# Performance work log

Hardware: AMD Instinct MI355X
Metric: run time of the kernel (lower is better)

## Reference

```python
"""One inference step of a 1-layer hybrid streaming encoder (chunk-causal, CHUNK = 64).

Layer: h += W_out( sig(g_A) * W_oA(attnA * silu(zA)) + sig(g_B) * W_oB(ssmB * silu(zB)) ),
where all of q,k,v,zA,u,zB,g_A,g_B come from ONE combined projection of RMSNorm(h);
then h += sigmoid(h W_pg) * (p W_pp) (per-layer input embedding); final RMSNorm.
  mixer A: sliding-window GQA (window 128 rounded to whole chunks: own chunk + 2 previous
           chunks), learned per-head attention sinks, partial rotary (first 16 of 64 dims,
           theta 500000), banded 64-query blocks.
  mixer B: S5-style diagonal complex SSM, 32 groups of 16 channels, each group drives one
           64-dim complex state (ZOH, per-group step), lax.associative_scan over positions,
           y = Re(C h) + D u, then half-GLU: z = gelu(y); z * sigmoid(z W_glu).

Inputs:
  x_prompt (BATCH, SEQ, D_MODEL), x_sample (DEC_BATCH, DEC_SEQ, D_MODEL)
  p_prompt (DEPTH, BATCH, SEQ, 256), p_sample (DEPTH, DEC_BATCH, DEC_SEQ, 256)
  cache_attn_k / cache_attn_v (DEPTH, DEC_BATCH, WINDOW, N_KV_HEADS, HEAD_DIM)  rotated keys / values
      of positions PAST_LEN-WINDOW .. PAST_LEN-1
  state_ssm_re / state_ssm_im (DEPTH, DEC_BATCH, SSM_GROUPS, SSM_STATE)  carried complex state
Outputs (tuple):
  y_prompt (BATCH, SEQ, D_MODEL), y_sample (DEC_BATCH, DEC_SEQ, D_MODEL),
  new_k_prompt, new_v_prompt (DEPTH, BATCH, WINDOW, N_KV_HEADS, HEAD_DIM)      last WINDOW rows
  new_ssm_re_prompt, new_ssm_im_prompt (DEPTH, BATCH, SSM_GROUPS, SSM_STATE)  final states
  new_k_sample, new_v_sample (DEPTH, DEC_BATCH, WINDOW, N_KV_HEADS, HEAD_DIM) updated rolling buffer
  new_ssm_re_sample, new_ssm_im_sample (DEPTH, DEC_BATCH, SSM_GROUPS, SSM_STATE)
"""
import math
import jax, jax.numpy as jnp
from jax import lax

D_MODEL = 1024
BATCH = 8
SEQ = 2048
DEPTH = 1
DEC_BATCH = 8
DEC_SEQ = 64
PAST_LEN = 1024

CHUNK = 64
WINDOW = 128
WIN_CHUNKS = WINDOW // CHUNK
N_HEADS = 8
N_KV_HEADS = 2
HEAD_DIM = 64
Q_PER_KV = N_HEADS // N_KV_HEADS
ATTN_WIDTH = N_HEADS * HEAD_DIM
KV_WIDTH = N_KV_HEADS * HEAD_DIM
ROT_DIM = HEAD_DIM // 4
ROPE_THETA = 500000.0
SSM_WIDTH = D_MODEL // 2
SSM_GROUP = 16
SSM_GROUPS = SSM_WIDTH // SSM_GROUP
SSM_STATE = 64
PLE_DIM = 256
N_BRANCH = 2
IN_WIDTH = 2 * ATTN_WIDTH + 2 * KV_WIDTH + 2 * SSM_WIDTH + N_BRANCH * D_MODEL
EPS = 1e-6


def rmsnorm(x, gain):
    xf = x.astype(jnp.float32)
    y = xf * lax.rsqrt(jnp.mean(xf * xf, axis=-1, keepdims=True) + EPS) * gain.astype(jnp.float32)
    return y.astype(x.dtype)


def rope_partial(x, pos):
    half = ROT_DIM // 2
    inv = jnp.power(ROPE_THETA, -jnp.arange(half, dtype=jnp.float32) * 2.0 / ROT_DIM)
    ang = pos.astype(jnp.float32)[:, None] * inv[None, :]
    cos = jnp.cos(ang)[None, :, None, :]
    sin = jnp.sin(ang)[None, :, None, :]
    xf = x.astype(jnp.float32)
    x1, x2, rest = xf[..., :half], xf[..., half:ROT_DIM], xf[..., ROT_DIM:]
    out = jnp.concatenate([x1 * cos - x2 * sin, x2 * cos + x1 * sin, rest], axis=-1)
    return out.astype(x.dtype)


def sink_attention(q, k, v, valid, sinks):
    f32 = jnp.float32
    s = jnp.einsum('bnqhgd,bnkhd->bnhgqk', q.astype(f32), k.astype(f32)) * (HEAD_DIM ** -0.5)
    if valid is not None:
        s = jnp.where(valid[None, :, None, None, None, :], s, -jnp.inf)
    sink = sinks.astype(f32).reshape(N_KV_HEADS, Q_PER_KV)[None, None, :, :, None, None]
    m = jnp.maximum(jnp.max(s, axis=-1, keepdims=True), sink)
    e = jnp.exp(s - m)
    w = e / (jnp.sum(e, axis=-1, keepdims=True) + jnp.exp(sink - m))
    o = jnp.einsum('bnhgqk,bnkhd->bnqhgd', w, v.astype(f32))
    return o.astype(q.dtype)


def prompt_attention(q, k, v, sinks):
    b, t = q.shape[0], q.shape[1]
    nc = t // CHUNK
    pad = WIN_CHUNKS * CHUNK
    qc = q.reshape(b, nc, CHUNK, N_KV_HEADS, Q_PER_KV, HEAD_DIM)

    def band(x):
        xp = jnp.pad(x, ((0, 0), (pad, 0), (0, 0), (0, 0)))
        xc = xp.reshape(b, nc + WIN_CHUNKS, CHUNK, N_KV_HEADS, HEAD_DIM)
        return jnp.concatenate([xc[:, j:j + nc] for j in range(WIN_CHUNKS + 1)], axis=2)

    key_pos = (jnp.arange(nc)[:, None] - WIN_CHUNKS) * CHUNK + jnp.arange((WIN_CHUNKS + 1) * CHUNK)[None, :]
    o = sink_attention(qc, band(k), band(v), key_pos >= 0, sinks)
    return o.reshape(b, t, ATTN_WIDTH), k[:, -WINDOW:], v[:, -WINDOW:]


def sample_attention(q, k, v, cache_k, cache_v, sinks):
    b, s = q.shape[0], q.shape[1]
    kk = jnp.concatenate([cache_k.astype(k.dtype), k], axis=1)
    vv = jnp.concatenate([cache_v.astype(v.dtype), v], axis=1)
    qs = q.reshape(b, 1, s, N_KV_HEADS, Q_PER_KV, HEAD_DIM)
    o = sink_attention(qs, kk[:, None], vv[:, None], None, sinks)
    return o.reshape(b, s, ATTN_WIDTH), kk[:, -WINDOW:], vv[:, -WINDOW:]


def ssm_branch(u, h0_re, h0_im, a_re, a_im, log_dt, b_re, b_im, c_re, c_im, d_skip, w_glu):
    f32 = jnp.float32
    bsz, t, _ = u.shape
    lam = lax.complex(a_re.astype(f32), a_im.astype(f32))
    dt = jnp.exp(log_dt.astype(f32))[:, None]
    a_bar = jnp.exp(lam * dt)
    bmat = lax.complex(b_re.astype(f32), b_im.astype(f32))
    b_bar = ((a_bar - 1.0) / lam)[..., None] * bmat
    cmat = lax.complex(c_re.astype(f32), c_im.astype(f32))
    uf = u.astype(f32)
    ug = uf.reshape(bsz, t, SSM_GROUPS, SSM_GROUP).astype(jnp.complex64)
    bu = jnp.einsum('gpc,btgc->btgp', b_bar, ug)
    if h0_re is not None:
        h0 = lax.complex(h0_re.astype(f32), h0_im.astype(f32))
        bu = bu.at[:, 0].add(a_bar[None] * h0)
    a_seq = jnp.broadcast_to(a_bar, bu.shape)

    def combine(left, right):
        a1, b1 = left
        a2, b2 = right
        return a1 * a2, a2 * b1 + b2

    _, h = lax.associative_scan(combine, (a_seq, bu), axis=1)
    y = jnp.einsum('gcp,btgp->btgc', cmat, h).real.reshape(bsz, t, SSM_WIDTH)
    y = y + d_skip.astype(f32) * uf
    z = jax.nn.gelu(y)
    z = z * jax.nn.sigmoid(z @ w_glu.astype(f32))
    h_last = h[:, -1]
    return z.astype(u.dtype), h_last.real, h_last.imag


def trunk_layer(h, p, pos, attend, h0_re, h0_im, norm_gain, w_in, w_o_attn,
                ssm_a_re, ssm_a_im, ssm_log_dt, ssm_b_re, ssm_b_im, ssm_c_re, ssm_c_im,
                ssm_d, ssm_w_glu, w_o_ssm, w_out, w_ple_gate, w_ple_proj):
    b, t, _ = h.shape
    xn = rmsnorm(h, norm_gain)
    z = xn @ w_in
    o0 = ATTN_WIDTH
    o1 = o0 + KV_WIDTH
    o2 = o1 + KV_WIDTH
    o3 = o2 + ATTN_WIDTH
    o4 = o3 + SSM_WIDTH
    o5 = o4 + SSM_WIDTH
    o6 = o5 + D_MODEL
    q = rope_partial(z[..., :o0].reshape(b, t, N_HEADS, HEAD_DIM), pos)
    k = rope_partial(z[..., o0:o1].reshape(b, t, N_KV_HEADS, HEAD_DIM), pos)
    v = z[..., o1:o2].reshape(b, t, N_KV_HEADS, HEAD_DIM)
    z_attn = z[..., o2:o3]
    u = z[..., o3:o4]
    z_ssm = z[..., o4:o5]
    g_attn = z[..., o5:o6]
    g_ssm = z[..., o6:]

    attn, k_state, v_state = attend(q, k, v)
    ssm, s_re, s_im = ssm_branch(u, h0_re, h0_im, ssm_a_re, ssm_a_im, ssm_log_dt, ssm_b_re,
                                 ssm_b_im, ssm_c_re, ssm_c_im, ssm_d, ssm_w_glu)
    ya = (attn * jax.nn.silu(z_attn)) @ w_o_attn
    ys = (ssm * jax.nn.silu(z_ssm)) @ w_o_ssm
    merged = jax.nn.sigmoid(g_attn) * ya + jax.nn.sigmoid(g_ssm) * ys
    h = h + merged @ w_out
    h = h + jax.nn.sigmoid(h @ w_ple_gate) * (p @ w_ple_proj)
    return h, k_state, v_state, s_re, s_im


def setup_inputs(seed: int = 0) -> dict:
    key = jax.random.key(seed)
    ks = jax.random.split(key, 32)
    nrm = jax.random.normal
    f32 = jnp.float32
    d = {}
    d["x_prompt"] = nrm(ks[0], (BATCH, SEQ, D_MODEL), f32)
    d["x_sample"] = nrm(ks[1], (DEC_BATCH, DEC_SEQ, D_MODEL), f32)
    d["p_prompt"] = nrm(ks[2], (DEPTH, BATCH, SEQ, PLE_DIM), f32)
    d["p_sample"] = nrm(ks[3], (DEPTH, DEC_BATCH, DEC_SEQ, PLE_DIM), f32)
    d["cache_attn_k"] = nrm(ks[4], (DEPTH, DEC_BATCH, WINDOW, N_KV_HEADS, HEAD_DIM), f32)
    d["cache_attn_v"] = nrm(ks[5], (DEPTH, DEC_BATCH, WINDOW, N_KV_HEADS, HEAD_DIM), f32)
    d["state_ssm_re"] = 0.1 * nrm(ks[6], (DEPTH, DEC_BATCH, SSM_GROUPS, SSM_STATE), f32)
    d["state_ssm_im"] = 0.1 * nrm(ks[7], (DEPTH, DEC_BATCH, SSM_GROUPS, SSM_STATE), f32)
    d["norm_gain"] = 1.0 + 0.02 * nrm(ks[8], (DEPTH, D_MODEL), f32)
    d["w_in"] = nrm(ks[9], (DEPTH, D_MODEL, IN_WIDTH), f32) * D_MODEL ** -0.5
    d["attn_sinks"] = 0.5 * nrm(ks[10], (DEPTH, N_HEADS), f32)
    d["w_o_attn"] = nrm(ks[11], (DEPTH, ATTN_WIDTH, D_MODEL), f32) * ATTN_WIDTH ** -0.5
    d["ssm_a_re"] = -0.5 + 0.01 * nrm(ks[12], (DEPTH, SSM_GROUPS, SSM_STATE), f32)
    d["ssm_a_im"] = (math.pi * jnp.arange(SSM_STATE, dtype=f32))[None, None, :] + 0.01 * nrm(ks[13], (DEPTH, SSM_GROUPS, SSM_STATE), f32)
    d["ssm_log_dt"] = jax.random.uniform(ks[14], (DEPTH, SSM_GROUPS), f32, math.log(1e-3), math.log(1e-1))
    d["ssm_b_re"] = nrm(ks[15], (DEPTH, SSM_GROUPS, SSM_STATE, SSM_GROUP), f32) * (2 * SSM_GROUP) ** -0.5
    d["ssm_b_im"] = nrm(ks[16], (DEPTH, SSM_GROUPS, SSM_STATE, SSM_GROUP), f32) * (2 * SSM_GROUP) ** -0.5
    d["ssm_c_re"] = nrm(ks[17], (DEPTH, SSM_GROUPS, SSM_GROUP, SSM_STATE), f32) * SSM_STATE ** -0.5
    d["ssm_c_im"] = nrm(ks[18], (DEPTH, SSM_GROUPS, SSM_GROUP, SSM_STATE), f32) * SSM_STATE ** -0.5
    d["ssm_d"] = nrm(ks[19], (DEPTH, SSM_WIDTH), f32)
    d["ssm_w_glu"] = nrm(ks[20], (DEPTH, SSM_WIDTH, SSM_WIDTH), f32) * SSM_WIDTH ** -0.5
    d["w_o_ssm"] = nrm(ks[21], (DEPTH, SSM_WIDTH, D_MODEL), f32) * SSM_WIDTH ** -0.5
    d["w_out"] = nrm(ks[22], (DEPTH, D_MODEL, D_MODEL), f32) * D_MODEL ** -0.5
    d["w_ple_gate"] = nrm(ks[23], (DEPTH, D_MODEL, D_MODEL), f32) * D_MODEL ** -0.5
    d["w_ple_proj"] = nrm(ks[24], (DEPTH, PLE_DIM, D_MODEL), f32) * PLE_DIM ** -0.5
    d["final_norm_gain"] = 1.0 + 0.02 * nrm(ks[25], (D_MODEL,), f32)
    return d


def reference(x_prompt, x_sample, p_prompt, p_sample, cache_attn_k, cache_attn_v,
              state_ssm_re, state_ssm_im, norm_gain, w_in, attn_sinks, w_o_attn,
              ssm_a_re, ssm_a_im, ssm_log_dt, ssm_b_re, ssm_b_im, ssm_c_re, ssm_c_im,
              ssm_d, ssm_w_glu, w_o_ssm, w_out, w_ple_gate, w_ple_proj, final_norm_gain):
    pos_p = jnp.arange(x_prompt.shape[1])
    pos_s = PAST_LEN + jnp.arange(x_sample.shape[1])
    h_p, h_s = x_prompt, x_sample
    kp_l, vp_l, rp_l, ip_l, ks_l, vs_l, rs_l, is_l = [], [], [], [], [], [], [], []
    for i in range(DEPTH):
        lw = (norm_gain[i], w_in[i], w_o_attn[i], ssm_a_re[i], ssm_a_im[i], ssm_log_dt[i],
              ssm_b_re[i], ssm_b_im[i], ssm_c_re[i], ssm_c_im[i], ssm_d[i], ssm_w_glu[i],
              w_o_ssm[i], w_out[i], w_ple_gate[i], w_ple_proj[i])
        sinks = attn_sinks[i]
        ck, cv = cache_attn_k[i], cache_attn_v[i]
        h_p, kp, vp, rp, ip = trunk_layer(
            h_p, p_prompt[i], pos_p,
            lambda q, k, v: prompt_attention(q, k, v, sinks),
            None, None, *lw)
        h_s, ks_, vs_, rs_, is_ = trunk_layer(
            h_s, p_sample[i], pos_s,
            lambda q, k, v: sample_attention(q, k, v, ck, cv, sinks),
            state_ssm_re[i], state_ssm_im[i], *lw)
        kp_l.append(kp); vp_l.append(vp); rp_l.append(rp); ip_l.append(ip)
        ks_l.append(ks_); vs_l.append(vs_); rs_l.append(rs_); is_l.append(is_)
    y_prompt = rmsnorm(h_p, final_norm_gain)
    y_sample = rmsnorm(h_s, final_norm_gain)
    new_k_prompt = jnp.stack(kp_l)
    new_v_prompt = jnp.stack(vp_l)
    new_ssm_re_prompt = jnp.stack(rp_l)
    new_ssm_im_prompt = jnp.stack(ip_l)
    new_k_sample = jnp.stack(ks_l)
    new_v_sample = jnp.stack(vs_l)
    new_ssm_re_sample = jnp.stack(rs_l)
    new_ssm_im_sample = jnp.stack(is_l)
    return (y_prompt, y_sample, new_k_prompt, new_v_prompt, new_ssm_re_prompt, new_ssm_im_prompt,
            new_k_sample, new_v_sample, new_ssm_re_sample, new_ssm_im_sample)
```

## Files before the change

### kernel.hip

```cpp
#include <hip/hip_runtime.h>
#include <cstdio>
#include <cstdint>

typedef float f32x2_t __attribute__((ext_vector_type(2)));
typedef __bf16 bf16x2_t __attribute__((ext_vector_type(2)));
__device__ __forceinline__ unsigned cvtpk_s(float lo, float hi) { f32x2_t v = {lo, hi}; bf16x2_t b = __builtin_convertvector(v, bf16x2_t); return __builtin_bit_cast(unsigned, b); }
__device__ __forceinline__ float bf_lo(unsigned w) { return __uint_as_float(w << 16); }
__device__ __forceinline__ float bf_hi(unsigned w) { return __uint_as_float(w & 0xffff0000u); }
__device__ __forceinline__ float fast_exp(float x) { return __builtin_amdgcn_exp2f(x * 1.4426950408889634f); }
__device__ __forceinline__ float sigmoid_f(float x) { return __builtin_amdgcn_rcpf(1.0f + fast_exp(-x)); }
__device__ __forceinline__ float silu_f(float x) { return x * sigmoid_f(x); }
__device__ __forceinline__ float gelu_tanh_f(float x) { const float u = 1.5957691216057308f * (x + 0.044715f * x * x * x); return x * sigmoid_f(u); }

constexpr int DM = 1024, SEQ = 2048, NB = 8, DSEQ = 64, MP = NB * SEQ  , MS = NB * DSEQ  , M = MP + MS  ;
constexpr int INW = 4352, PLE = 256, PAST = 1024;
constexpr float EPS = 1e-6f;
constexpr size_t OFF_Y = 0, OFF_KP = (size_t)M * DM, OFF_VP = OFF_KP + 131072, OFF_SRP = OFF_VP + 131072, OFF_SIP = OFF_SRP + 16384,
                 OFF_KS = OFF_SIP + 16384, OFF_VS = OFF_KS + 131072, OFF_SRS = OFF_VS + 131072, OFF_SIS = OFF_SRS + 16384, OUT_TOTAL = OFF_SIS + 16384;

constexpr size_t MiB = 1u << 20;
constexpr size_t WS_CTL = 0, CTL_ZERO_BYTES = 1 * MiB;
constexpr size_t WS_WIN = 2 * MiB;
constexpr size_t WS_WST = 11 * MiB;
constexpr size_t WS_WGLU = 13 * MiB;
constexpr size_t WS_WOUT = 14 * MiB;
constexpr size_t WS_WPG = 16 * MiB;
constexpr size_t WS_WPP = 18 * MiB;
constexpr size_t WS_ROPE = 19 * MiB;
constexpr size_t WS_SSMB = 19 * MiB + 256 * 1024;
constexpr size_t WS_SSMC = 19 * MiB + 512 * 1024;
constexpr size_t WS_APOW = 19 * MiB + 768 * 1024;
constexpr size_t WS_SLOC = 20 * MiB;
constexpr size_t WS_SSQ = 24 * MiB;
constexpr size_t WS_XN = 32 * MiB;
constexpr size_t WS_P = 66 * MiB;
constexpr size_t WS_Q = 75 * MiB;
constexpr size_t WS_K = 92 * MiB;
constexpr size_t WS_V = 97 * MiB;
constexpr size_t WS_ZA = 102 * MiB;
constexpr size_t WS_U = 119 * MiB;
constexpr size_t WS_ZS = 136 * MiB;
constexpr size_t WS_GA = 153 * MiB;
constexpr size_t WS_GS = 186 * MiB;
constexpr size_t WS_AST = 219 * MiB;
constexpr size_t WS_END = 252 * MiB;
static_assert(WS_XN + (size_t)M * 1024 * 2 <= WS_P && WS_P + (size_t)M * 256 * 2 <= WS_Q && WS_Q + (size_t)M * 512 * 2 <= WS_K && WS_K + (size_t)M * 128 * 2 <= WS_V && WS_V + (size_t)M * 128 * 2 <= WS_ZA &&
              WS_ZA + (size_t)M * 512 * 2 <= WS_U && WS_U + (size_t)M * 512 * 2 <= WS_ZS && WS_ZS + (size_t)M * 512 * 2 <= WS_GA && WS_GA + (size_t)M * 1024 * 2 <= WS_GS && WS_GS + (size_t)M * 1024 * 2 <= WS_AST &&
              WS_AST + (size_t)2 * M * 512 * 2 <= WS_END && WS_WIN + (size_t)INW * 1024 * 2 <= WS_WST && WS_SSQ + (size_t)M * 16 * 4 <= WS_XN, "d_ws map");
constexpr int CW_TMO = 0, CW_BAR = 4096;

namespace pg8 {
#define PG8_LAS __attribute__((address_space(3)))
typedef unsigned short bf16_t;
typedef short bf16x8 __attribute__((ext_vector_type(8)));
typedef float f32x4 __attribute__((ext_vector_type(4)));
typedef unsigned u32x4 __attribute__((ext_vector_type(4)));
constexpr int BM = 256, BK = 64, HALF = 128, HTB = HALF * BK * 2  , STAGE_BYTES = 8 * HTB, NXCD = 8, WGM = 8;

__host__ __device__ __forceinline__ int lds_byte(int r, int c) { const int st = (r >> 4) * 2 + (c >> 5), rr = r & 15, cc = c & 31, ob = rr * 64 + cc * 2; return st * 1024 + (ob ^ (((ob >> 9) & 1) << 5)); }
__host__ __device__ __forceinline__ void stage_rc(int b, int& R, int& C) { const int st = b / 1024, sb = b % 1024, swz = sb ^ (((sb >> 9) & 1) << 5); R = (st >> 1) * 16 + swz / 64; C = (st & 1) * 32 + (swz % 64) / 2; }
__host__ __device__ __forceinline__ int perm32(int rho) { const int n = rho >> 4, i = rho & 15; return 8 * (i >> 2) + 4 * n + (i & 3); }

struct Unit { int pm, pn; };
struct Gemm { const bf16_t* A; const bf16_t* Bt; int M, N, K; };

struct StaticOrder {
    int nM, nN, nwg, G, c;
    __host__ __device__ void init(int M, int N, int G_, int c_) { nM = M / BM; nN = N / BM; nwg = nM * nN; G = G_; c = c_; }
    __host__ __device__ bool next(int i, Unit& u) const {
        const long L = (long)i * G + c; if (L >= nwg) return false;
        int wgid = (int)L; { const int q = nwg / NXCD, r = nwg % NXCD, xcd = wgid % NXCD, off = wgid / NXCD; wgid = (xcd < r ? xcd * (q + 1) : r * (q + 1) + (xcd - r) * q) + off; }
        const int nig = WGM * nN, gid = wgid / nig, fm = gid * WGM, gsz = (nM - fm) < WGM ? (nM - fm) : WGM;
        u.pm = fm + ((wgid % nig) % gsz); u.pn = (wgid % nig) / gsz; return true;
    }
    __device__ __forceinline__ void a_ready(const Unit&) const {}
    __device__ __forceinline__ void done(const Unit&) const {}
};


struct PairOrder {
    StaticOrder base; int dM, dN;
    __host__ __device__ bool next(int i, Unit& u) const { if (!base.next(i >> 1, u)) return false; if (i & 1) { u.pm += dM; u.pn += dN; } return true; }
    __device__ __forceinline__ void a_ready(const Unit&) const {}
    __device__ __forceinline__ void done(const Unit&) const {}
};

__device__ __forceinline__ u32x4 pack8(const f32x4 a, const f32x4 b) { u32x4 w; w.x = cvtpk_s(a[0], a[1]); w.y = cvtpk_s(a[2], a[3]); w.z = cvtpk_s(b[0], b[1]); w.w = cvtpk_s(b[2], b[3]); return w; }
__device__ __forceinline__ void unpack8(const u32x4 w, f32x4& a, f32x4& b) { a[0] = bf_lo(w.x); a[1] = bf_hi(w.x); a[2] = bf_lo(w.y); a[3] = bf_hi(w.y); b[0] = bf_lo(w.z); b[1] = bf_hi(w.z); b[2] = bf_lo(w.w); b[3] = bf_hi(w.w); }

struct EpiIn {
    static constexpr bool PERM = true, AFTER_DRAIN = false, CHAIN = false;
    unsigned char* ws; float* out;
    __device__ __forceinline__ void operator()(f32x4 (&acc)[2][2][4][2], const Unit& u, int wr, int wc, int fr, int fq) const {
        bf16_t* const Q = (bf16_t*)(ws + WS_Q); bf16_t* const Kb = (bf16_t*)(ws + WS_K); bf16_t* const Vb = (bf16_t*)(ws + WS_V); bf16_t* const ZA = (bf16_t*)(ws + WS_ZA);
        bf16_t* const U = (bf16_t*)(ws + WS_U); bf16_t* const ZS = (bf16_t*)(ws + WS_ZS); bf16_t* const GA = (bf16_t*)(ws + WS_GA); bf16_t* const GS = (bf16_t*)(ws + WS_GS);
        const float* const rope = (const float*)(ws + WS_ROPE);
        const int pn = u.pn;
        const int rowb = u.pm * BM + wr * 64 + fr;
        const int cw = wc * 32 + 8 * fq;
        bf16_t* dst; int ld, cbase, mode;
        if (pn < 2)       { dst = Q;  ld = 512;  cbase = pn * 256;        mode = 3; }
        else if (pn == 2) { dst = Kb; ld = 128;  cbase = 0;               mode = 4; }
        else if (pn < 5)  { dst = ZA; ld = 512;  cbase = (pn - 3) * 256;  mode = 1; }
        else if (pn < 7)  { dst = U;  ld = 512;  cbase = (pn - 5) * 256;  mode = 0; }
        else if (pn < 9)  { dst = ZS; ld = 512;  cbase = (pn - 7) * 256;  mode = 1; }
        else if (pn < 13) { dst = GA; ld = 1024; cbase = (pn - 9) * 256;  mode = 2; }
        else              { dst = GS; ld = 1024; cbase = (pn - 13) * 256; mode = 2; }
        const bool ropew = ((wc & 1) == 0);
#pragma unroll
        for (int ai = 0; ai < 2; ++ai)
#pragma unroll
            for (int m = 0; m < 4; ++m) {
                const int row = rowb + ai * HALF + m * 16;
                const int pos = row < MP ? (row & (SEQ - 1)) : PAST + ((row - MP) & (DSEQ - 1));
#pragma unroll
                for (int bj = 0; bj < 2; ++bj) {
                    f32x4 v0 = acc[ai][bj][m][0], v1 = acc[ai][bj][m][1];
                    if (mode == 1) {
#pragma unroll
                        for (int j = 0; j < 4; ++j) { v0[j] = silu_f(v0[j]); v1[j] = silu_f(v1[j]); }
                    } else if (mode == 2) {
#pragma unroll
                        for (int j = 0; j < 4; ++j) { v0[j] = sigmoid_f(v0[j]); v1[j] = sigmoid_f(v1[j]); }
                    } else if (mode == 3 || (mode == 4 && bj == 0)) {
                        if (ropew) {
                            f32x4 p0, p1;
#pragma unroll
                            for (int j = 0; j < 4; ++j) { p0[j] = __shfl_xor(v0[j], 16); p1[j] = __shfl_xor(v1[j], 16); }
                            if (fq < 2) {
                                const f32x4* cs = (const f32x4*)(rope + (size_t)pos * 16);
                                const f32x4 c01 = cs[0], c23 = cs[1], c45 = cs[2], c67 = cs[3];
                                const float sg = fq == 0 ? -1.f : 1.f;
                                v0[0] = v0[0] * c01[0] + sg * p0[0] * c01[1]; v0[1] = v0[1] * c01[2] + sg * p0[1] * c01[3];
                                v0[2] = v0[2] * c23[0] + sg * p0[2] * c23[1]; v0[3] = v0[3] * c23[2] + sg * p0[3] * c23[3];
                                v1[0] = v1[0] * c45[0] + sg * p1[0] * c45[1]; v1[1] = v1[1] * c45[2] + sg * p1[1] * c45[3];
                                v1[2] = v1[2] * c67[0] + sg * p1[2] * c67[1]; v1[3] = v1[3] * c67[2] + sg * p1[3] * c67[3];
                            }
                        }
                    }
                    if (mode == 4) {
                        bf16_t* d2 = bj == 0 ? Kb : Vb;
                        *(u32x4*)(d2 + (size_t)row * 128 + cw) = pack8(v0, v1);
                        float* w = nullptr;
                        if (u.pm >= MP / BM) { const int rs = row - MP; w = out + (bj == 0 ? OFF_KS : OFF_VS) + ((size_t)((rs >> 6) * 128 + 64 + (rs & 63))) * 128 + cw; }
                        else if ((u.pm & 7) == 7 && ai == 1) { const int t = row & (SEQ - 1); w = out + (bj == 0 ? OFF_KP : OFF_VP) + ((size_t)((row >> 11) * 128 + (t - (SEQ - 128)))) * 128 + cw; }
                        if (w) { *(f32x4*)w = v0; *(f32x4*)(w + 4) = v1; }
                    } else {
                        *(u32x4*)(dst + (size_t)row * ld + cbase + bj * HALF + cw) = pack8(v0, v1);
                    }
                }
            }
    }
};

struct EpiMerge {
    static constexpr bool PERM = true, AFTER_DRAIN = false, CHAIN = true;
    unsigned char* ws;
    static constexpr int nMt = M / BM;
    __device__ __forceinline__ void operator()(f32x4 (&acc)[2][2][4][2], const Unit& u, int wr, int wc, int fr, int fq) const {
        const bf16_t* const GA = (const bf16_t*)(ws + WS_GA); const bf16_t* const GS = (const bf16_t*)(ws + WS_GS); bf16_t* const MG = (bf16_t*)(ws + WS_XN);
        const bool second = u.pn >= 4;
        const int pm = second ? u.pm - nMt : u.pm, pn = second ? u.pn - 4 : u.pn;
        const int rowb = pm * BM + wr * 64 + fr, colb = pn * BM + wc * 32 + 8 * fq;
#pragma unroll
        for (int ai = 0; ai < 2; ++ai)
#pragma unroll
            for (int m = 0; m < 4; ++m) {
                const size_t ro = (size_t)(rowb + ai * HALF + m * 16) * DM + colb;
#pragma unroll
                for (int bj = 0; bj < 2; ++bj) {
                    f32x4 s0, s1; unpack8(*(const u32x4*)(GS + ro + bj * HALF), s0, s1);
                    if (!second) {
                        f32x4 a0, a1; unpack8(*(const u32x4*)(GA + ro + bj * HALF), a0, a1);
#pragma unroll
                        for (int j = 0; j < 4; ++j) { acc[ai][bj][m][0][j] *= a0[j] * __builtin_amdgcn_rcpf(s0[j]); acc[ai][bj][m][1][j] *= a1[j] * __builtin_amdgcn_rcpf(s1[j]); }
                    } else {
                        *(u32x4*)(MG + ro + bj * HALF) = pack8(acc[ai][bj][m][0] * s0, acc[ai][bj][m][1] * s1);
                    }
                }
                asm volatile("" ::: "memory");
            }
    }
};

struct EpiH1 {
    static constexpr bool PERM = true, AFTER_DRAIN = false, CHAIN = false;
    const float *xp, *xs; float* out; unsigned char* ws;
    __device__ __forceinline__ void operator()(f32x4 (&acc)[2][2][4][2], const Unit& u, int wr, int wc, int fr, int fq) const {
        bf16_t* const H1B = (bf16_t*)(ws + WS_GA);
        const int rowb = u.pm * BM + wr * 64 + fr, colb = u.pn * BM + wc * 32 + 8 * fq;
        const float* xb = u.pm < MP / BM ? xp : xs - (size_t)MP * DM;
#pragma unroll
        for (int ai = 0; ai < 2; ++ai)
#pragma unroll
            for (int m = 0; m < 4; ++m) {
                const size_t ro = (size_t)(rowb + ai * HALF + m * 16) * DM + colb;
#pragma unroll
                for (int bj = 0; bj < 2; ++bj) {
                    const f32x4 h0 = *(const f32x4*)(xb + ro + bj * HALF) + acc[ai][bj][m][0], h1 = *(const f32x4*)(xb + ro + bj * HALF + 4) + acc[ai][bj][m][1];
                    *(f32x4*)(out + ro + bj * HALF) = h0; *(f32x4*)(out + ro + bj * HALF + 4) = h1;
                    *(u32x4*)(H1B + ro + bj * HALF) = pack8(h0, h1);
                }
                asm volatile("" ::: "memory");
            }
    }
};

struct EpiPP {
    static constexpr bool PERM = true, AFTER_DRAIN = false, CHAIN = false;
    unsigned char* ws;
    __device__ __forceinline__ void operator()(f32x4 (&acc)[2][2][4][2], const Unit& u, int wr, int wc, int fr, int fq) const {
        bf16_t* const PP = (bf16_t*)(ws + WS_GS);
        const int rowb = u.pm * BM + wr * 64 + fr, colb = u.pn * BM + wc * 32 + 8 * fq;
#pragma unroll
        for (int ai = 0; ai < 2; ++ai)
#pragma unroll
            for (int m = 0; m < 4; ++m) {
                const size_t ro = (size_t)(rowb + ai * HALF + m * 16) * DM + colb;
#pragma unroll
                for (int bj = 0; bj < 2; ++bj) *(u32x4*)(PP + ro + bj * HALF) = pack8(acc[ai][bj][m][0], acc[ai][bj][m][1]);
            }
    }
};

struct EpiH2 {
    static constexpr bool PERM = true, AFTER_DRAIN = false, CHAIN = false;
    float* out; unsigned char* ws;
    __device__ __forceinline__ void operator()(f32x4 (&acc)[2][2][4][2], const Unit& u, int wr, int wc, int fr, int fq) const {
        const bf16_t* const PP = (const bf16_t*)(ws + WS_GS); float* const ssq = (float*)(ws + WS_SSQ);
        const int rowb = u.pm * BM + wr * 64 + fr, colb = u.pn * BM + wc * 32 + 8 * fq;
#pragma unroll
        for (int ai = 0; ai < 2; ++ai)
#pragma unroll
            for (int m = 0; m < 4; ++m) {
                const int row = rowb + ai * HALF + m * 16;
                const size_t ro = (size_t)row * DM + colb;
                float sq = 0.f;
#pragma unroll
                for (int bj = 0; bj < 2; ++bj) {
                    f32x4 p0, p1; unpack8(*(const u32x4*)(PP + ro + bj * HALF), p0, p1);
                    f32x4 h0 = *(const f32x4*)(out + ro + bj * HALF), h1 = *(const f32x4*)(out + ro + bj * HALF + 4);
#pragma unroll
                    for (int j = 0; j < 4; ++j) { h0[j] += sigmoid_f(acc[ai][bj][m][0][j]) * p0[j]; h1[j] += sigmoid_f(acc[ai][bj][m][1][j]) * p1[j]; sq += h0[j] * h0[j] + h1[j] * h1[j]; }
                    *(f32x4*)(out + ro + bj * HALF) = h0; *(f32x4*)(out + ro + bj * HALF + 4) = h1;
                }
                sq += __shfl_xor(sq, 16); sq += __shfl_xor(sq, 32);
                if (fq == 0) ssq[(size_t)row * 16 + u.pn * 4 + wc] = sq;
                asm volatile("" ::: "memory");
            }
    }
};

template <class Epi, class Sched, bool ALIGN_EPI = false, bool SP2 = false>
__device__ __forceinline__ void gemm_phase(PG8_LAS unsigned char* lds, const Gemm g, const Sched& S, const Epi& E) {
    int tid = threadIdx.x; asm volatile("" : "+v"(tid));
    const int wid = __builtin_amdgcn_readfirstlane(tid >> 6), lane = tid & 63, wr = wid >> 2, wc = wid & 3, fr = lane & 15, fq = lane >> 4;
    int K = g.K; asm volatile("" : "+s"(K));
    const int nt = K / BK;
    unsigned voffA[2], voffB[2];
#pragma unroll
    for (int i = 0; i < 2; ++i) { int R, C; stage_rc(tid * 16 + i * 8192, R, C); const int Rb = Epi::PERM ? ((R & ~31) + perm32(R & 31)) : R;
        voffA[i] = (unsigned)(R * K + C) * 2u; voffB[i] = (unsigned)(Rb * K + C) * 2u; }
    const size_t kstep = (size_t)(BK * 2);
    const size_t hstep = (size_t)HALF * K * 2;
    const size_t tstep = 2 * hstep;
    const unsigned ldsw = (unsigned)wid * 1024u;
    const int aoff = lds_byte(wr * 64 + fr, fq * 8), boff = lds_byte(wc * 32 + fr, fq * 8);
#define PG8_SA(b, h) (((b) * 2 + (h)) * HTB)
#define PG8_SB(b, h) ((4 + (b) * 2 + (h)) * HTB)
#define PG8_STAGE(bufoff, gbase, voff) do { _Pragma("unroll") for (int _i = 0; _i < 2; ++_i) \
        __builtin_amdgcn_global_load_lds((const unsigned*)((const char*)(gbase) + (voff)[_i]), (PG8_LAS unsigned*)(lds + (bufoff) + ldsw + _i * 8192), 16, 0, 0); } while (0)
#define PG8_LDA(dst, b, h) do { _Pragma("unroll") for (int m = 0; m < 4; ++m) _Pragma("unroll") for (int k = 0; k < 2; ++k) dst[m][k] = *(const PG8_LAS bf16x8*)(lds + PG8_SA(b, h) + aoff + m * 2048 + k * 1024); } while (0)
#define PG8_LDB(dst, b, h) do { _Pragma("unroll") for (int n = 0; n < 2; ++n) _Pragma("unroll") for (int k = 0; k < 2; ++k) dst[n][k] = *(const PG8_LAS bf16x8*)(lds + PG8_SB(b, h) + boff + n * 2048 + k * 1024); } while (0)
#define PG8_MMA(ai, bj, At, Bt) do { __builtin_amdgcn_s_setprio(1); _Pragma("unroll") for (int m = 0; m < 4; ++m) _Pragma("unroll") for (int n = 0; n < 2; ++n) _Pragma("unroll") for (int k = 0; k < 2; ++k) \
        acc[ai][bj][m][n] = __builtin_amdgcn_mfma_f32_16x16x32_bf16(Bt[n][k], At[m][k], acc[ai][bj][m][n], 0, 0, 0); __builtin_amdgcn_s_setprio(0); } while (0)
#define PG8_WAIT_V(n) asm volatile("s_waitcnt vmcnt(" #n ")" ::: "memory")
#define PG8_WAIT_L(n) asm volatile("s_waitcnt lgkmcnt(" #n ")" ::: "memory")
#define PG8_BAR __builtin_amdgcn_s_barrier()
#define PG8_SCHED __builtin_amdgcn_sched_barrier(0)
    Unit cur, nxt; int ui = 0;
    if (!S.next(0, cur)) return;
    f32x4 acc[2][2][4][2];
#pragma unroll
    for (int a = 0; a < 2; ++a)
#pragma unroll
        for (int b = 0; b < 2; ++b)
#pragma unroll
            for (int m = 0; m < 4; ++m)
#pragma unroll
                for (int n = 0; n < 2; ++n) acc[a][b][m][n] = (f32x4){0.f, 0.f, 0.f, 0.f};
    bf16x8 At[4][2], B0[2][2], B1[2][2];
    const char* cA = (const char*)g.A + (size_t)cur.pm * tstep; const char* cB = (const char*)g.Bt + (size_t)cur.pn * tstep;
    S.a_ready(cur);
    if constexpr (SP2) {
        PG8_STAGE(PG8_SB(0, 0), cB, voffB); PG8_STAGE(PG8_SB(0, 1), cB + hstep, voffB); PG8_STAGE(PG8_SA(0, 0), cA, voffA); PG8_STAGE(PG8_SA(0, 1), cA + hstep, voffA);
        if (wr == 1) PG8_BAR;
        PG8_WAIT_V(2); PG8_BAR;
        PG8_STAGE(PG8_SB(1, 0), cB + kstep, voffB); PG8_STAGE(PG8_SA(1, 0), cA + kstep, voffA); PG8_STAGE(PG8_SB(1, 1), cB + hstep + kstep, voffB);
        PG8_WAIT_V(6); PG8_BAR;
    } else {
        PG8_STAGE(PG8_SB(0, 0), cB, voffB); PG8_STAGE(PG8_SA(0, 0), cA, voffA); PG8_STAGE(PG8_SB(0, 1), cB + hstep, voffB); PG8_STAGE(PG8_SA(0, 1), cA + hstep, voffA);
        if (wr == 1) PG8_BAR;
        PG8_WAIT_V(4); PG8_BAR;
        PG8_STAGE(PG8_SB(1, 0), cB + kstep, voffB); PG8_STAGE(PG8_SA(1, 0), cA + kstep, voffA); PG8_STAGE(PG8_SB(1, 1), cB + hstep + kstep, voffB);
        PG8_WAIT_V(6); PG8_BAR;
    }
    for (;;) {
        const bool has_next = S.next(ui + 1, nxt);
        const char* nA = has_next ? (const char*)g.A + (size_t)nxt.pm * tstep : cA; const char* nB = has_next ? (const char*)g.Bt + (size_t)nxt.pn * tstep : cB;
        for (int t = 0; t < nt; t += 2) {
            const bool last = (t == nt - 2);
            const char* a1 = cA + (size_t)(t + 1) * kstep;
            const char* a2 = last ? nA : cA + (size_t)(t + 2) * kstep; const char* b2 = last ? nB : cB + (size_t)(t + 2) * kstep;
            const char* a3 = a2 + kstep; const char* b3 = b2 + kstep;
            if (last && has_next) S.a_ready(nxt);
            if constexpr (SP2) {
            PG8_LDB(B0, 0, 0); PG8_LDB(B1, 0, 1); PG8_SCHED; PG8_LDA(At, 0, 0); PG8_STAGE(PG8_SA(1, 1), a1 + hstep, voffA);
            PG8_WAIT_V(8); PG8_WAIT_L(0); PG8_BAR; PG8_MMA(0, 0, At, B0); PG8_MMA(0, 1, At, B1); PG8_BAR; PG8_SCHED;
            PG8_LDA(At, 0, 1); PG8_STAGE(PG8_SB(0, 0), b2, voffB); PG8_STAGE(PG8_SB(0, 1), b2 + hstep, voffB); PG8_STAGE(PG8_SA(0, 0), a2, voffA);
            PG8_WAIT_V(8); PG8_WAIT_L(0); PG8_BAR; PG8_MMA(1, 0, At, B0); PG8_MMA(1, 1, At, B1); PG8_BAR; PG8_SCHED;
            PG8_LDB(B0, 1, 0); PG8_LDB(B1, 1, 1); PG8_SCHED; PG8_LDA(At, 1, 0); PG8_STAGE(PG8_SA(0, 1), a2 + hstep, voffA);
            PG8_WAIT_V(8); PG8_WAIT_L(0); PG8_BAR; PG8_MMA(0, 0, At, B0); PG8_MMA(0, 1, At, B1); PG8_BAR; PG8_SCHED;
            PG8_LDA(At, 1, 1); PG8_STAGE(PG8_SB(1, 0), b3, voffB); PG8_STAGE(PG8_SB(1, 1), b3 + hstep, voffB); PG8_STAGE(PG8_SA(1, 0), a3, voffA);
            PG8_WAIT_V(8); PG8_WAIT_L(0); PG8_BAR; PG8_MMA(1, 0, At, B0); PG8_MMA(1, 1, At, B1); PG8_BAR; PG8_SCHED;
            } else {
            PG8_LDB(B0, 0, 0); PG8_SCHED; PG8_LDA(At, 0, 0); PG8_STAGE(PG8_SA(1, 1), a1 + hstep, voffA);
            PG8_WAIT_L(8); PG8_BAR; PG8_WAIT_L(0); PG8_MMA(0, 0, At, B0); PG8_BAR; PG8_SCHED;
            PG8_LDB(B1, 0, 1); PG8_STAGE(PG8_SB(0, 0), b2, voffB);
            PG8_BAR; PG8_WAIT_L(0); PG8_MMA(0, 1, At, B1); PG8_BAR;
            PG8_LDA(At, 0, 1); PG8_STAGE(PG8_SA(0, 0), a2, voffA);
            PG8_BAR; PG8_WAIT_L(0); PG8_MMA(1, 0, At, B0); PG8_BAR; PG8_SCHED;
            PG8_STAGE(PG8_SB(0, 1), b2 + hstep, voffB);
            PG8_WAIT_V(6); PG8_BAR; PG8_MMA(1, 1, At, B1); PG8_BAR;
            PG8_LDB(B0, 1, 0); PG8_SCHED; PG8_LDA(At, 1, 0); PG8_STAGE(PG8_SA(0, 1), a2 + hstep, voffA);
            PG8_WAIT_L(8); PG8_BAR; PG8_WAIT_L(0); PG8_MMA(0, 0, At, B0); PG8_BAR; PG8_SCHED;
            PG8_LDB(B1, 1, 1); PG8_STAGE(PG8_SB(1, 0), b3, voffB);
            PG8_BAR; PG8_WAIT_L(0); PG8_MMA(0, 1, At, B1); PG8_BAR;
            PG8_LDA(At, 1, 1); PG8_STAGE(PG8_SA(1, 0), a3, voffA);
            PG8_BAR; PG8_WAIT_L(0); PG8_MMA(1, 0, At, B0); PG8_BAR; PG8_SCHED;
            PG8_STAGE(PG8_SB(1, 1), b3 + hstep, voffB);
            PG8_WAIT_V(6); PG8_BAR; PG8_MMA(1, 1, At, B1); PG8_BAR;
            }
        }
        if constexpr (ALIGN_EPI) { if (wr == 0) PG8_BAR; }
        if constexpr (!Epi::AFTER_DRAIN) { E(acc, cur, wr, wc, fr, fq); S.done(cur); }
        if (!has_next) break;
        if (!(Epi::CHAIN && (ui & 1) == 0)) {
#pragma unroll
        for (int a = 0; a < 2; ++a)
#pragma unroll
            for (int b = 0; b < 2; ++b)
#pragma unroll
                for (int m = 0; m < 4; ++m)
#pragma unroll
                    for (int n = 0; n < 2; ++n) acc[a][b][m][n] = (f32x4){0.f, 0.f, 0.f, 0.f};
        }
        cur = nxt; cA = nA; cB = nB; ++ui;
        if constexpr (ALIGN_EPI) { if (wr == 1) PG8_BAR; }
    }
    PG8_WAIT_V(0);
    if constexpr (!ALIGN_EPI) { if (wr == 0) PG8_BAR; }
    PG8_BAR;
    if constexpr (Epi::AFTER_DRAIN) { E.fused(acc, cur, wr, wc, fr, fq, lds, wid, lane); S.done(cur); }
#undef PG8_SA
#undef PG8_SB
#undef PG8_STAGE
#undef PG8_LDA
#undef PG8_LDB
#undef PG8_MMA
#undef PG8_WAIT_V
#undef PG8_WAIT_L
#undef PG8_BAR
#undef PG8_SCHED
}
}


constexpr int NWAVES = 8;
#ifndef MK_N_LAUNCHES
#define MK_N_LAUNCHES 1
#endif
constexpr int N_PHASES = 8;
constexpr int N_LAUNCHES = MK_N_LAUNCHES;

constexpr int RING_BYTES = 131072;
constexpr int KL_STRIDE = 144, VT_STRIDE = 400;
constexpr int LDS_KL = 0, LDS_VT = 192 * KL_STRIDE;
constexpr int ZL_STRIDE = 1040, HL_STRIDE = 272;
constexpr int LDS_ZL = 0, LDS_HL = 64 * ZL_STRIDE  , HL_WAVE = 32 * HL_STRIDE  , LDS_HP = LDS_HL + NWAVES * HL_WAVE  , LDS_P3_END = LDS_HP + 16384  ;
constexpr int MISC_OFF = LDS_P3_END;
constexpr int LDS_BYTES = 153600;
static_assert(MISC_OFF + 512 <= LDS_BYTES && LDS_VT + 64 * VT_STRIDE <= RING_BYTES, "LDS map");

#define GAS __attribute__((address_space(1)))
#define LAS __attribute__((address_space(3)))
typedef unsigned short bf16;
typedef unsigned v4u __attribute__((ext_vector_type(4)));
typedef unsigned v2u __attribute__((ext_vector_type(2)));
typedef float f32x4 __attribute__((ext_vector_type(4)));
typedef float f32x16 __attribute__((ext_vector_type(16)));
typedef short bf16x8 __attribute__((ext_vector_type(8)));
typedef GAS unsigned gu32;
#define RLX_AGENT __ATOMIC_RELAXED, __HIP_MEMORY_SCOPE_AGENT
#define LDS_WAIT() asm volatile("s_waitcnt lgkmcnt(0)" ::: "memory")
#define VM_WAIT() asm volatile("s_waitcnt vmcnt(0)" ::: "memory")
__device__ __forceinline__ unsigned pk2(float lo, float hi) { return cvtpk_s(lo, hi); }
__device__ __forceinline__ bf16 f2bf(float f) { return (bf16)(cvtpk_s(f, 0.f) & 0xffffu); }

#define XB_TMO      128
#define XB_XCNT(j)  (256  + 64 * (j))
#define XB_XSUB(j)  (1280 + 64 * (j))
#define XB_XGEN(j)  (2304 + 64 * (j))
#define XB_TOP      3328
#define XB_TOPGEN   3392
#define XCD_BAR_WORDS 3456
#define XB_SPIN_CAP (1u << 18)

__device__ __forceinline__ unsigned xb_ld(unsigned* p)              { return __hip_atomic_load(p, __ATOMIC_RELAXED, __HIP_MEMORY_SCOPE_AGENT); }
__device__ __forceinline__ unsigned xb_add(unsigned* p, unsigned v) { return __hip_atomic_fetch_add(p, v, __ATOMIC_RELAXED, __HIP_MEMORY_SCOPE_AGENT); }
__device__ __forceinline__ unsigned xb_xcc_id() { return (unsigned)__builtin_amdgcn_s_getreg((3 << 11) | 20) & 0xFu; }
#define XB_SPIN(cond, bar) do { unsigned _sp = 0; while (cond) { __builtin_amdgcn_s_sleep(1); \
    if ((++_sp & 255u) == 0u) { if (xb_ld(&(bar)[XB_TMO])) break; if (_sp > XB_SPIN_CAP) { atomicAdd(&(bar)[XB_TMO], 1u); break; } } } } while (0)

struct XcdBarrier { unsigned* bar; unsigned x; volatile LAS unsigned* st; };

__device__ __forceinline__ XcdBarrier xcd_barrier_post(unsigned* bar, volatile LAS unsigned* st) {
    XcdBarrier b; b.bar = bar; b.x = xb_xcc_id(); b.st = st;
    if (threadIdx.x == 0) (void)xb_add(&bar[XB_XCNT(b.x)], 1u);
    return b;
}
__device__ __forceinline__ void xcd_barrier_complete(unsigned* bar, unsigned x, unsigned& nloc, unsigned& nx) {
    const unsigned G = gridDim.x * gridDim.y * gridDim.z;
    unsigned sum, cnt, mine, sp = 0u;
    for (;;) {
        sum = 0u; cnt = 0u; mine = 0u;
#pragma unroll
        for (unsigned j = 0; j < 16; ++j) { const unsigned c = xb_ld(&bar[XB_XCNT(j)]); sum += c; cnt += (c > 0u) ? 1u : 0u; mine = (j == x) ? c : mine; }
        if (sum == G) break;
        __builtin_amdgcn_s_sleep(1);
        if ((++sp & 255u) == 0u) { if (xb_ld(&bar[XB_TMO])) break; if (sp > XB_SPIN_CAP) { atomicAdd(&bar[XB_TMO], 1u); break; } }
    }
    nloc = mine > 0u ? mine : 1u; nx = cnt > 0u ? cnt : 1u;
}
__device__ __forceinline__ void xcd_barrier(const XcdBarrier& b) {
    asm volatile("s_waitcnt vmcnt(0)" ::: "memory");
    __syncthreads();
    if (threadIdx.x == 0) {
        unsigned* bar = b.bar;
        __builtin_amdgcn_s_waitcnt(0);
        unsigned nloc = b.st[0], nx = b.st[1];
        if (nloc == 0u) { xcd_barrier_complete(bar, b.x, nloc, nx); b.st[0] = nloc; b.st[1] = nx; }
        const unsigned old = xb_add(&bar[XB_XSUB(b.x)], 1u);
        const unsigned gen = old / nloc;
        if (old + 1u == (gen + 1u) * nloc) {
            __builtin_amdgcn_fence(__ATOMIC_RELEASE, "agent");
            asm volatile("s_waitcnt vmcnt(0)" ::: "memory");
            const unsigned og = xb_add(&bar[XB_TOP], 1u);
            const unsigned tg = og / nx;
            if (og + 1u == (tg + 1u) * nx) xb_add(&bar[XB_TOPGEN], 1u);
            else XB_SPIN(xb_ld(&bar[XB_TOPGEN]) == tg, bar);
            __builtin_amdgcn_fence(__ATOMIC_ACQUIRE, "agent");
            xb_add(&bar[XB_XGEN(b.x)], 1u);
            asm volatile("s_waitcnt vmcnt(0)" ::: "memory");
        } else {
            XB_SPIN(xb_ld(&bar[XB_XGEN(b.x)]) == gen, bar);
            __builtin_amdgcn_fence(__ATOMIC_ACQUIRE, "agent");
            asm volatile("s_waitcnt vmcnt(0)" ::: "memory");
        }
    }
    __syncthreads();
}

struct Args {
    const float *x_prompt, *x_sample, *p_prompt, *p_sample, *cache_k, *cache_v, *st_re, *st_im, *norm_gain, *w_in, *sinks, *w_o_attn,
                *a_re, *a_im, *log_dt, *b_re, *b_im, *c_re, *c_im, *ssm_d, *w_glu, *w_o_ssm, *w_out, *w_pg, *w_pp, *fgain;
    float* out; unsigned char* ws; int ph_lo, ph_hi;
};
typedef const __attribute__((address_space(4))) Args* AP;
__device__ __forceinline__ AP args_ptr() { AP p = (AP)__builtin_amdgcn_kernarg_segment_ptr(); asm volatile("" : "+s"(p)); return p; }

__device__ __forceinline__ float wave_sum(float v) {
#pragma unroll
    for (int o = 1; o < 64; o <<= 1) v += __shfl_xor(v, o);
    return v;
}
__device__ __forceinline__ void p0_transpose_item(const float* W, int K, int N, bf16* WT, int row_off, LAS float* scr, int item, int lane) {
    const int nblk = N / 32, kb = item / nblk, nb = item % nblk, k0 = 64 * kb, n0 = 32 * nb;
#pragma unroll 8
    for (int i = 0; i < 32; ++i) { const int kk = 2 * i + (lane >> 5); scr[kk * 33 + (lane & 31)] = W[(size_t)(k0 + kk) * N + n0 + (lane & 31)]; }
    LDS_WAIT(); asm volatile("" ::: "memory");
    const int c = lane & 7;
#pragma unroll
    for (int j = 0; j < 4; ++j) { const int n = (lane >> 3) + 8 * j; const LAS float* s = scr + (8 * c) * 33 + n;
        v4u o; o.x = pk2(s[0 * 33], s[1 * 33]); o.y = pk2(s[2 * 33], s[3 * 33]); o.z = pk2(s[4 * 33], s[5 * 33]); o.w = pk2(s[6 * 33], s[7 * 33]);
        *(GAS v4u*)(WT + (size_t)(row_off + n0 + n) * K + k0 + 8 * c) = o; }
    LDS_WAIT(); asm volatile("" ::: "memory");
}
__device__ __forceinline__ void rms_row_to_bf16(const float* xrow, const float* gain, bf16* orow, int lane) {
    const GAS f32x4* xr = (const GAS f32x4*)xrow + lane; const GAS f32x4* gr = (const GAS f32x4*)gain + lane;
    f32x4 v[4]; float s = 0.f;
#pragma unroll
    for (int j = 0; j < 4; ++j) { v[j] = xr[64 * j]; s += (v[j].x * v[j].x + v[j].y * v[j].y) + (v[j].z * v[j].z + v[j].w * v[j].w); }
    const float r = 1.f / sqrtf(wave_sum(s) * (1.f / DM) + EPS);
    GAS v2u* o8 = (GAS v2u*)orow + lane;
#pragma unroll
    for (int j = 0; j < 4; ++j) { const f32x4 g = gr[64 * j]; v2u o; o.x = pk2(v[j].x * r * g.x, v[j].y * r * g.y); o.y = pk2(v[j].z * r * g.z, v[j].w * r * g.w); o8[64 * j] = o; }
}
__device__ __forceinline__ void sincos_d(double x, double& s, double& c) {
    const double k = __builtin_rint(x * 0.63661977236758134);
    double r = __builtin_fma(-k, 1.5707963267948966, x); r = __builtin_fma(-k, 6.123233995736766e-17, r);
    const int q = ((int)k) & 3;
    const double r2 = r * r;
    double sp = 1.0 / 355687428096000.0;
    sp = sp * r2 - 1.0 / 1307674368000.0; sp = sp * r2 + 1.0 / 6227020800.0; sp = sp * r2 - 1.0 / 39916800.0; sp = sp * r2 + 1.0 / 362880.0;
    sp = sp * r2 - 1.0 / 5040.0; sp = sp * r2 + 1.0 / 120.0; sp = sp * r2 - 1.0 / 6.0; sp = sp * r2 + 1.0; sp = sp * r;
    double cp = 1.0 / 20922789888000.0;
    cp = cp * r2 - 1.0 / 87178291200.0; cp = cp * r2 + 1.0 / 479001600.0; cp = cp * r2 - 1.0 / 3628800.0; cp = cp * r2 + 1.0 / 40320.0;
    cp = cp * r2 - 1.0 / 720.0; cp = cp * r2 + 1.0 / 24.0; cp = cp * r2 - 0.5; cp = cp * r2 + 1.0;
    s = (q == 0) ? sp : (q == 1) ? cp : (q == 2) ? -sp : -cp;
    c = (q == 0) ? cp : (q == 1) ? -sp : (q == 2) ? -cp : sp;
}
__device__ __forceinline__ double exp_d(double x) {
    const double k = __builtin_rint(x * 1.4426950408889634);
    double r = __builtin_fma(-k, 0.6931471805599453, x); r = __builtin_fma(-k, 2.3190468138462996e-17, r);
    double p = 1.0 / 6227020800.0;
    p = p * r + 1.0 / 479001600.0; p = p * r + 1.0 / 39916800.0; p = p * r + 1.0 / 3628800.0; p = p * r + 1.0 / 362880.0; p = p * r + 1.0 / 40320.0; p = p * r + 1.0 / 5040.0;
    p = p * r + 1.0 / 720.0; p = p * r + 1.0 / 120.0; p = p * r + 1.0 / 24.0; p = p * r + 1.0 / 6.0; p = p * r + 0.5; p = p * r + 1.0; p = p * r + 1.0;
    const long long bits = (long long)(1023 + (int)k) << 52;
    return p * __builtin_bit_cast(double, bits);
}
__device__ __forceinline__ double expm1_small_d(double x) {
    double p = 1.0 / 479001600.0;
    p = p * x + 1.0 / 39916800.0; p = p * x + 1.0 / 3628800.0; p = p * x + 1.0 / 362880.0; p = p * x + 1.0 / 40320.0; p = p * x + 1.0 / 5040.0;
    p = p * x + 1.0 / 720.0; p = p * x + 1.0 / 120.0; p = p * x + 1.0 / 24.0; p = p * x + 1.0 / 6.0; p = p * x + 0.5; p = p * x + 1.0;
    return p * x;
}

__device__ __forceinline__ void p0_prologue(AP a, LAS unsigned char* lds, int wave, int lane) {
    unsigned char* ws = a->ws;
    LAS float* scr = (LAS float*)(lds + wave * 16384);
    const int gw = blockIdx.x * NWAVES + wave, NGW = gridDim.x * NWAVES;
    const int gt = gw * 64 + lane, NGT = NGW * 64;
    constexpr int I_IN = (1024 / 64) * (INW / 32), I_OA = (512 / 64) * (1024 / 32), I_OS = I_OA, I_GL = (512 / 64) * (512 / 32), I_OUT = (1024 / 64) * (1024 / 32), I_PG = I_OUT, I_PP = (256 / 64) * (1024 / 32);
    constexpr int NITEMS = I_IN + I_OA + I_OS + I_GL + I_OUT + I_PG + I_PP;
    for (int it = gw; it < NITEMS; it += NGW) {
        int r = it;
        if (r < I_IN)  { p0_transpose_item(a->w_in, 1024, INW, (bf16*)(ws + WS_WIN), 0, scr, r, lane); continue; } r -= I_IN;
        if (r < I_OA)  { p0_transpose_item(a->w_o_attn, 512, 1024, (bf16*)(ws + WS_WST), 0, scr, r, lane); continue; } r -= I_OA;
        if (r < I_OS)  { p0_transpose_item(a->w_o_ssm, 512, 1024, (bf16*)(ws + WS_WST), 1024, scr, r, lane); continue; } r -= I_OS;
        if (r < I_GL)  { p0_transpose_item(a->w_glu, 512, 512, (bf16*)(ws + WS_WGLU), 0, scr, r, lane); continue; } r -= I_GL;
        if (r < I_OUT) { p0_transpose_item(a->w_out, 1024, 1024, (bf16*)(ws + WS_WOUT), 0, scr, r, lane); continue; } r -= I_OUT;
        if (r < I_PG)  { p0_transpose_item(a->w_pg, 1024, 1024, (bf16*)(ws + WS_WPG), 0, scr, r, lane); continue; } r -= I_PG;
        p0_transpose_item(a->w_pp, 256, 1024, (bf16*)(ws + WS_WPP), 0, scr, r, lane);
    }
    for (int m = gw; m < M; m += NGW) {
        const float* xrow = m < MP ? a->x_prompt + (size_t)m * DM : a->x_sample + (size_t)(m - MP) * DM;
        rms_row_to_bf16(xrow, a->norm_gain, (bf16*)(ws + WS_XN) + (size_t)m * DM, lane);
        const float* prow = m < MP ? a->p_prompt + (size_t)m * PLE : a->p_sample + (size_t)(m - MP) * PLE;
        const f32x4 pv = ((const GAS f32x4*)prow)[lane];
        v2u o; o.x = pk2(pv.x, pv.y); o.y = pk2(pv.z, pv.w);
        ((GAS v2u*)((bf16*)(ws + WS_P) + (size_t)m * PLE))[lane] = o;
    }
    for (int i = gt; i < 2 * 16384; i += NGT) {
        const int which = i >> 14, j = i & 16383, b = j >> 11, r = j & 2047;
        const float* src = (which ? a->cache_v : a->cache_k) + (size_t)b * 16384 + 8192;
        float* dst = a->out + (which ? OFF_VS : OFF_KS) + (size_t)b * 16384;
        ((GAS f32x4*)dst)[r] = ((const GAS f32x4*)src)[r];
    }
    for (int i = gt; i < 2048 * 8; i += NGT) {
        const int pos = i >> 3, f = i & 7;
        const double INV[8] = {1.0, 0.19392274474868576, 0.03760603093086393, 0.007292664737217109, 0.001414213562373095, 0.0002742481756762073, 5.318295896944988e-05, 1.031338537721246e-05};
        double inv = INV[0];
#pragma unroll
        for (int q = 1; q < 8; ++q) inv = (f == q) ? INV[q] : inv;
        const float ang = (float)pos * (float)inv;
        double s, c; sincos_d((double)ang, s, c);
        float* rt = (float*)(ws + WS_ROPE) + (size_t)i * 2; rt[0] = (float)c; rt[1] = (float)s;
    }
    for (int it = gt; it < 32 * 64; it += NGT) {
        const int g = it >> 6, p = it & 63;
        const double lr = (double)a->a_re[it], li = (double)a->a_im[it], dt = exp_d((double)a->log_dt[g]);
        const double xr = lr * dt, th = li * dt;
        double sn, cs, sh, ch; sincos_d(th, sn, cs); sincos_d(0.5 * th, sh, ch);
        const double em1 = expm1_small_d(xr), ex = em1 + 1.0;
        const double ar = ex * cs, ai = ex * sn;
        const double ur = em1 * cs - 2.0 * sh * sh, ui = ai;
        const double den = lr * lr + li * li;
        const double cr = (ur * lr + ui * li) / den, ci = (ui * lr - ur * li) / den;
        bf16* Bb = (bf16*)(ws + WS_SSMB);
#pragma unroll
        for (int c = 0; c < 16; ++c) {
            const double br = (double)a->b_re[(size_t)it * 16 + c], bi = (double)a->b_im[(size_t)it * 16 + c];
            Bb[(size_t)(g * 128 + p) * 16 + c] = f2bf((float)(cr * br - ci * bi));
            Bb[(size_t)(g * 128 + 64 + p) * 16 + c] = f2bf((float)(cr * bi + ci * br));
        }
        bf16* Cm = (bf16*)(ws + WS_SSMC);
        const int kq = 4 * (p & 31) + 2 * (p >> 5);
#pragma unroll
        for (int co = 0; co < 16; ++co) {
            Cm[(size_t)(g * 16 + co) * 128 + kq] = f2bf(a->c_re[(size_t)(g * 16 + co) * 64 + p]);
            Cm[(size_t)(g * 16 + co) * 128 + kq + 1] = f2bf(-a->c_im[(size_t)(g * 16 + co) * 64 + p]);
        }
        float* ap = (float*)(ws + WS_APOW) + (size_t)it * 12;
        const double a2r = ar * ar - ai * ai, a2i = 2.0 * ar * ai;
        const double a3r = a2r * ar - a2i * ai, a3i = a2r * ai + a2i * ar;
        const double a4r = a2r * a2r - a2i * a2i, a4i = 2.0 * a2r * a2i;
        const double a8r = a4r * a4r - a4i * a4i, a8i = 2.0 * a4r * a4i;
        double pr = a8r, pi = a8i;
#pragma unroll
        for (int q = 0; q < 3; ++q) { const double t = pr * pr - pi * pi; pi = 2.0 * pr * pi; pr = t; }
        ap[0] = (float)ar; ap[1] = (float)ai; ap[2] = (float)a2r; ap[3] = (float)a2i; ap[4] = (float)a3r; ap[5] = (float)a3i;
        ap[6] = (float)a4r; ap[7] = (float)a4i; ap[8] = (float)a8r; ap[9] = (float)a8i; ap[10] = (float)pr; ap[11] = (float)pi;
    }
}

#define MFMA32(a, b, c) __builtin_amdgcn_mfma_f32_32x32x16_bf16((a), (b), (c), 0, 0, 0)
#define MFMA16(a, b, c) __builtin_amdgcn_mfma_f32_16x16x32_bf16((a), (b), (c), 0, 0, 0)
__device__ __forceinline__ bf16x8 pack_regs8(const f32x16& x, const int s) {
    v4u p; p.x = cvtpk_s(x[8 * s + 0], x[8 * s + 1]); p.y = cvtpk_s(x[8 * s + 2], x[8 * s + 3]); p.z = cvtpk_s(x[8 * s + 4], x[8 * s + 5]); p.w = cvtpk_s(x[8 * s + 6], x[8 * s + 7]);
    return __builtin_bit_cast(bf16x8, p);
}
__device__ __forceinline__ void attn_unit(AP a, LAS unsigned char* lds, int unit, int tid, int wave, int lane) {
    asm volatile("" : "+v"(tid), "+v"(lane));
    unsigned char* ws = a->ws;
    const bf16* Qb = (const bf16*)(ws + WS_Q); const bf16* Kb = (const bf16*)(ws + WS_K); const bf16* Vb = (const bf16*)(ws + WS_V);
    const bf16* ZA = (const bf16*)(ws + WS_ZA); bf16* A1 = (bf16*)(ws + WS_AST);
    const int kvh = unit & 1;
    const bool smp = unit >= 512;
    const int cr = smp ? 256 + ((unit - 512) >> 1) : (unit >> 1);
    const int row0 = cr * 64, c = cr & 31;
    const int kb_lo = smp ? 0 : (c >= 2 ? 0 : (2 - c) * 2);
#pragma unroll
    for (int i = 0; i < 3; ++i) {
        const int q = tid + 512 * i, key = q >> 3, ch = q & 7;
        v4u kv = {0u, 0u, 0u, 0u}, vv = {0u, 0u, 0u, 0u};
        if (smp) {
            if (key < 128) {
                const size_t o = ((size_t)((cr - 256) * 128 + key) * 2 + kvh) * 64 + ch * 8;
                const f32x4 k0 = *(const GAS f32x4*)(a->cache_k + o), k1 = *(const GAS f32x4*)(a->cache_k + o + 4);
                const f32x4 v0 = *(const GAS f32x4*)(a->cache_v + o), v1 = *(const GAS f32x4*)(a->cache_v + o + 4);
                kv.x = pk2(k0.x, k0.y); kv.y = pk2(k0.z, k0.w); kv.z = pk2(k1.x, k1.y); kv.w = pk2(k1.z, k1.w);
                vv.x = pk2(v0.x, v0.y); vv.y = pk2(v0.z, v0.w); vv.z = pk2(v1.x, v1.y); vv.w = pk2(v1.z, v1.w);
            } else {
                const size_t o = (size_t)(row0 + key - 128) * 128 + kvh * 64 + ch * 8;
                kv = *(const GAS v4u*)(Kb + o); vv = *(const GAS v4u*)(Vb + o);
            }
        } else {
            const int kc = key >> 6;
            if (c - 2 + kc >= 0) {
                const size_t o = (size_t)(row0 + (kc - 2) * 64 + (key & 63)) * 128 + kvh * 64 + ch * 8;
                kv = *(const GAS v4u*)(Kb + o); vv = *(const GAS v4u*)(Vb + o);
            }
        }
        *(LAS v4u*)(lds + LDS_KL + key * KL_STRIDE + ch * 16) = kv;
        const int w = key & 15, pos = (key & ~15) | (w & 3) | ((w & 4) << 1) | ((w & 8) >> 1);
        LAS bf16* vt = (LAS bf16*)(lds + LDS_VT) + pos;
        const int d0 = ch * 8;
        vt[(d0 + 0) * (VT_STRIDE / 2)] = (bf16)(vv.x & 0xffffu); vt[(d0 + 1) * (VT_STRIDE / 2)] = (bf16)(vv.x >> 16);
        vt[(d0 + 2) * (VT_STRIDE / 2)] = (bf16)(vv.y & 0xffffu); vt[(d0 + 3) * (VT_STRIDE / 2)] = (bf16)(vv.y >> 16);
        vt[(d0 + 4) * (VT_STRIDE / 2)] = (bf16)(vv.z & 0xffffu); vt[(d0 + 5) * (VT_STRIDE / 2)] = (bf16)(vv.z >> 16);
        vt[(d0 + 6) * (VT_STRIDE / 2)] = (bf16)(vv.w & 0xffffu); vt[(d0 + 7) * (VT_STRIDE / 2)] = (bf16)(vv.w >> 16);
    }
    __syncthreads();
    const int hq = kvh * 4 + (wave >> 1), th = wave & 1, r32 = lane & 31, h = lane >> 5;
    const int qrow = row0 + th * 32 + r32;
    bf16x8 qf[4];
#pragma unroll
    for (int s = 0; s < 4; ++s) qf[s] = *(const GAS bf16x8*)(Qb + (size_t)qrow * 512 + hq * 64 + 16 * s + 8 * h);
    f32x16 st[6];
    const float SC = 0.125f * 1.4426950408889634f;
    const float sink2 = a->sinks[hq] * 1.4426950408889634f;
    float mx = sink2;
#pragma unroll
    for (int kb = 0; kb < 6; ++kb) {
#pragma unroll
        for (int r = 0; r < 16; ++r) st[kb][r] = 0.f;
        if (kb >= kb_lo) {
#pragma unroll
            for (int s = 0; s < 4; ++s) {
                const bf16x8 kf = *(const LAS bf16x8*)(lds + LDS_KL + (kb * 32 + r32) * KL_STRIDE + (16 * s + 8 * h) * 2);
                st[kb] = MFMA32(kf, qf[s], st[kb]);
            }
#pragma unroll
            for (int r = 0; r < 16; ++r) { st[kb][r] *= SC; mx = fmaxf(mx, st[kb][r]); }
        }
    }
    mx = fmaxf(mx, __shfl_xor(mx, 32));
    float sum = 0.f;
#pragma unroll
    for (int kb = 0; kb < 6; ++kb) {
        if (kb >= kb_lo) {
#pragma unroll
            for (int r = 0; r < 16; ++r) { const float e = __builtin_amdgcn_exp2f(st[kb][r] - mx); st[kb][r] = e; sum += e; }
        }
    }
    sum += __shfl_xor(sum, 32);
    const float inv = 1.0f / (sum + __builtin_amdgcn_exp2f(sink2 - mx));
    f32x16 o[2];
#pragma unroll
    for (int db = 0; db < 2; ++db)
#pragma unroll
        for (int r = 0; r < 16; ++r) o[db][r] = 0.f;
#pragma unroll
    for (int kb = 0; kb < 6; ++kb) {
        if (kb >= kb_lo) {
#pragma unroll
            for (int s = 0; s < 2; ++s) {
                const bf16x8 pf = pack_regs8(st[kb], s);
#pragma unroll
                for (int db = 0; db < 2; ++db) {
                    const bf16x8 vf = *(const LAS bf16x8*)(lds + LDS_VT + (db * 32 + r32) * VT_STRIDE + (kb * 32 + 16 * s + 8 * h) * 2);
                    o[db] = MFMA32(vf, pf, o[db]);
                }
            }
        }
    }
#pragma unroll
    for (int db = 0; db < 2; ++db)
#pragma unroll
        for (int g4 = 0; g4 < 4; ++g4) {
            const size_t off = (size_t)qrow * 512 + hq * 64 + db * 32 + 8 * g4 + 4 * h;
            const v2u z = *(const GAS v2u*)(ZA + off);
            v2u w; w.x = pk2(o[db][4 * g4 + 0] * inv * bf_lo(z.x), o[db][4 * g4 + 1] * inv * bf_hi(z.x)); w.y = pk2(o[db][4 * g4 + 2] * inv * bf_lo(z.y), o[db][4 * g4 + 3] * inv * bf_hi(z.y));
            *(GAS v2u*)(A1 + off) = w;
        }
    __syncthreads();
}

template <bool FULL>
__device__ __forceinline__ void ssm_group(AP a, LAS unsigned char* lds, int cr, int g, int wave, int lane) {
    asm volatile("" : "+v"(lane));
    unsigned char* ws = a->ws;
    const bf16* U = (const bf16*)(ws + WS_U); const bf16* Bb = (const bf16*)(ws + WS_SSMB); const bf16* Cm = (const bf16*)(ws + WS_SSMC);
    const float* apow = (const float*)(ws + WS_APOW);
    const int p32 = lane & 31, h = lane >> 5, row0 = cr * 64;
    LAS unsigned char* Hl = lds + LDS_HL + wave * HL_WAVE;
    const LAS float* Hp = (const LAS float*)(lds + LDS_HP);
    bf16x8 bb[4];
#pragma unroll
    for (int nb = 0; nb < 4; ++nb) bb[nb] = *(const GAS bf16x8*)(Bb + (size_t)(g * 128 + nb * 32 + p32) * 16 + 8 * h);
    float A1r[2], A1i[2], A2r[2], A2i[2], A3r[2], A3i[2], A4r[2], A4i[2], A8r[2], A8i[2], cyr[2], cyi[2];
#pragma unroll
    for (int pi = 0; pi < 2; ++pi) {
        const f32x4* ap = (const f32x4*)(apow + (size_t)(g * 64 + pi * 32 + p32) * 12);
        const f32x4 q0 = ap[0], q1 = ap[1], q2 = ap[2];
        A1r[pi] = q0[0]; A1i[pi] = q0[1]; A2r[pi] = q0[2]; A2i[pi] = q0[3]; A3r[pi] = q1[0]; A3i[pi] = q1[1]; A4r[pi] = q1[2]; A4i[pi] = q1[3]; A8r[pi] = q2[0]; A8i[pi] = q2[1];
        if (FULL) { cyr[pi] = Hp[g * 128 + pi * 32 + p32]; cyi[pi] = Hp[g * 128 + 64 + pi * 32 + p32]; } else { cyr[pi] = 0.f; cyi[pi] = 0.f; }
    }
    bf16x8 cmf[4];
    if (FULL) {
#pragma unroll
        for (int ks = 0; ks < 4; ++ks) cmf[ks] = *(const GAS bf16x8*)(Cm + (size_t)(g * 16 + (lane & 15)) * 128 + 32 * ks + 8 * (lane >> 4));
    }
#pragma unroll
    for (int tb = 0; tb < 2; ++tb) {
        const bf16x8 uf = *(const GAS bf16x8*)(U + (size_t)(row0 + tb * 32 + p32) * 512 + g * 16 + 8 * h);
        f32x16 x[4];
#pragma unroll
        for (int nb = 0; nb < 4; ++nb) {
#pragma unroll
            for (int r = 0; r < 16; ++r) x[nb][r] = 0.f;
            x[nb] = MFMA32(uf, bb[nb], x[nb]);
        }
#pragma unroll
        for (int pi = 0; pi < 2; ++pi) {
            f32x16& xr = x[pi]; f32x16& xi = x[2 + pi];
            const float a1r = A1r[pi], a1i = A1i[pi], a4r = A4r[pi], a4i = A4i[pi], a8r = A8r[pi], a8i = A8i[pi];
#pragma unroll
            for (int j = 0; j < 4; ++j) {
#pragma unroll
                for (int i = 1; i < 4; ++i) {
                    const float pr = xr[4 * j + i - 1], pim = xi[4 * j + i - 1];
                    xr[4 * j + i] += a1r * pr - a1i * pim;
                    xi[4 * j + i] += a1r * pim + a1i * pr;
                }
            }
            float Cr = cyr[pi], Ci = cyi[pi];
            float car[4], cai[4];
#pragma unroll
            for (int j = 0; j < 4; ++j) {
                const float er = xr[4 * j + 3], ei = xi[4 * j + 3];
                const float per = __shfl_xor(er, 32), pei = __shfl_xor(ei, 32);
                const float evr = h == 0 ? er : per, evi = h == 0 ? ei : pei;
                const float odr = h == 0 ? per : er, odi = h == 0 ? pei : ei;
                const float t4r = a4r * Cr - a4i * Ci + evr, t4i = a4r * Ci + a4i * Cr + evi;
                car[j] = h == 0 ? Cr : t4r; cai[j] = h == 0 ? Ci : t4i;
                const float Er = a4r * evr - a4i * evi + odr, Ei = a4r * evi + a4i * evr + odi;
                const float nr = a8r * Cr - a8i * Ci + Er, ni = a8r * Ci + a8i * Cr + Ei;
                Cr = nr; Ci = ni;
            }
            cyr[pi] = Cr; cyi[pi] = Ci;
            if (FULL) {
                const float pw_r[4] = {a1r, A2r[pi], A3r[pi], a4r}, pw_i[4] = {a1i, A2i[pi], A3i[pi], a4i};
#pragma unroll
                for (int j = 0; j < 4; ++j)
#pragma unroll
                    for (int i = 0; i < 4; ++i) {
                        const float hr = xr[4 * j + i] + pw_r[i] * car[j] - pw_i[i] * cai[j];
                        const float hi = xi[4 * j + i] + pw_r[i] * cai[j] + pw_i[i] * car[j];
                        const int trow = i + 8 * j + 4 * h;
                        *(LAS unsigned*)(Hl + trow * HL_STRIDE + p32 * 8 + pi * 4) = cvtpk_s(hr, hi);
                    }
            }
        }
        if (FULL) {
            const bf16* ZSdummy = nullptr; (void)ZSdummy;
            LAS unsigned char* Zl = lds + LDS_ZL;
            const int t16 = lane & 15, q4 = lane >> 4, ch = g * 16 + 4 * q4;
            const f32x4 dsk = *(const GAS f32x4*)(a->ssm_d + ch);
#pragma unroll
            for (int mt = 0; mt < 2; ++mt) {
                f32x4 ya = {0.f, 0.f, 0.f, 0.f};
#pragma unroll
                for (int ks = 0; ks < 4; ++ks) {
                    const bf16x8 hb = *(const LAS bf16x8*)(Hl + (16 * mt + t16) * HL_STRIDE + (32 * ks + 8 * q4) * 2);
                    ya = MFMA16(cmf[ks], hb, ya);
                }
                const int t = tb * 32 + 16 * mt + t16;
                const v2u uu = *(const GAS v2u*)(U + (size_t)(row0 + t) * 512 + ch);
                const float z0 = gelu_tanh_f(ya[0] + dsk[0] * bf_lo(uu.x)), z1 = gelu_tanh_f(ya[1] + dsk[1] * bf_hi(uu.x));
                const float z2 = gelu_tanh_f(ya[2] + dsk[2] * bf_lo(uu.y)), z3 = gelu_tanh_f(ya[3] + dsk[3] * bf_hi(uu.y));
                v2u w; w.x = pk2(z0, z1); w.y = pk2(z2, z3);
                *(LAS v2u*)(Zl + t * ZL_STRIDE + ch * 2) = w;
            }
        }
    }
    if (!FULL) {
        if (h == 0) {
            float* S = (float*)(ws + WS_SLOC) + (size_t)(cr * 32 + g) * 128;
#pragma unroll
            for (int pi = 0; pi < 2; ++pi) { S[pi * 32 + p32] = cyr[pi]; S[64 + pi * 32 + p32] = cyi[pi]; }
        }
    } else {
        const bool smp = cr >= 256;
        if ((smp || (cr & 31) == 31) && h == 0) {
            const int b = smp ? cr - 256 : cr >> 5;
            float* sr = a->out + (smp ? OFF_SRS : OFF_SRP) + (size_t)(b * 32 + g) * 64;
            float* si = a->out + (smp ? OFF_SIS : OFF_SIP) + (size_t)(b * 32 + g) * 64;
#pragma unroll
            for (int pi = 0; pi < 2; ++pi) { sr[pi * 32 + p32] = cyr[pi]; si[pi * 32 + p32] = cyi[pi]; }
        }
    }
}

__device__ __forceinline__ void ssm_local_unit(AP a, LAS unsigned char* lds, int cr, int wave, int lane) {
    for (int gi = 0; gi < 4; ++gi) ssm_group<false>(a, lds, cr, wave * 4 + gi, wave, lane);
}

__device__ __forceinline__ void ssm_full_unit(AP a, LAS unsigned char* lds, int cr, int tid, int wave, int lane) {
    asm volatile("" : "+v"(tid), "+v"(lane));
    unsigned char* ws = a->ws;
    const bool smp = cr >= 256; const int c = cr & 31, b = smp ? cr - 256 : cr >> 5, row0 = cr * 64;
    LAS float* Hp = (LAS float*)(lds + LDS_HP);
    const float* apow = (const float*)(ws + WS_APOW);
    const float* Sl = (const float*)(ws + WS_SLOC);
    {
        float hr[4] = {0.f, 0.f, 0.f, 0.f}, hi[4] = {0.f, 0.f, 0.f, 0.f};
        if (smp) {
#pragma unroll
            for (int i = 0; i < 4; ++i) { const int ci = tid + 512 * i; hr[i] = a->st_re[(size_t)b * 2048 + ci]; hi[i] = a->st_im[(size_t)b * 2048 + ci]; }
        } else if (c > 0) {
            float ar[4], ai[4];
#pragma unroll
            for (int i = 0; i < 4; ++i) { const int ci = tid + 512 * i; ar[i] = apow[(size_t)ci * 12 + 10]; ai[i] = apow[(size_t)ci * 12 + 11]; }
            for (int j0 = 0; j0 < c; j0 += 8) {
                float sr[8][4], si[8][4];
#pragma unroll
                for (int jj = 0; jj < 8; ++jj) {
                    const int j = (j0 + jj < c) ? j0 + jj : c - 1;
#pragma unroll
                    for (int i = 0; i < 4; ++i) { const int ci = tid + 512 * i; const float* S = Sl + (size_t)((b * 32 + j) * 32 + (ci >> 6)) * 128 + (ci & 63); sr[jj][i] = S[0]; si[jj][i] = S[64]; }
                }
#pragma unroll
                for (int jj = 0; jj < 8; ++jj) {
                    if (j0 + jj < c) {
#pragma unroll
                        for (int i = 0; i < 4; ++i) { const float nr = ar[i] * hr[i] - ai[i] * hi[i] + sr[jj][i], ni = ar[i] * hi[i] + ai[i] * hr[i] + si[jj][i]; hr[i] = nr; hi[i] = ni; }
                    }
                }
            }
        }
#pragma unroll
        for (int i = 0; i < 4; ++i) { const int ci = tid + 512 * i, g = ci >> 6, p = ci & 63; Hp[g * 128 + p] = hr[i]; Hp[g * 128 + 64 + p] = hi[i]; }
    }
    __syncthreads();
    for (int gi = 0; gi < 4; ++gi) ssm_group<true>(a, lds, cr, wave * 4 + gi, wave, lane);
    __syncthreads();
    {
        const bf16* Wg = (const bf16*)(ws + WS_WGLU); const bf16* ZS = (const bf16*)(ws + WS_ZS); bf16* S1 = (bf16*)(ws + WS_AST) + (size_t)M * 512;
        LAS unsigned char* Zl = lds + LDS_ZL;
        asm volatile("" : "+v"(lane));
        const int t16 = lane & 15, q4 = lane >> 4;
        f32x4 acc[4][4];
#pragma unroll
        for (int nt = 0; nt < 4; ++nt)
#pragma unroll
            for (int mt = 0; mt < 4; ++mt) acc[nt][mt] = (f32x4){0.f, 0.f, 0.f, 0.f};
#pragma unroll 4
        for (int ks = 0; ks < 16; ++ks) {
            bf16x8 af[4], zf[4];
#pragma unroll
            for (int nt = 0; nt < 4; ++nt) af[nt] = *(const GAS bf16x8*)(Wg + (size_t)(64 * wave + 16 * nt + t16) * 512 + 32 * ks + 8 * q4);
#pragma unroll
            for (int mt = 0; mt < 4; ++mt) zf[mt] = *(const LAS bf16x8*)(Zl + (16 * mt + t16) * ZL_STRIDE + (32 * ks + 8 * q4) * 2);
#pragma unroll
            for (int nt = 0; nt < 4; ++nt)
#pragma unroll
                for (int mt = 0; mt < 4; ++mt) acc[nt][mt] = MFMA16(af[nt], zf[mt], acc[nt][mt]);
        }
#pragma unroll
        for (int nt = 0; nt < 4; ++nt)
#pragma unroll
            for (int mt = 0; mt < 4; ++mt) {
                const int n0 = 64 * wave + 16 * nt + 4 * q4, t = 16 * mt + t16;
                const v2u z = *(const LAS v2u*)(Zl + t * ZL_STRIDE + n0 * 2);
                const v2u zs = *(const GAS v2u*)(ZS + (size_t)(row0 + t) * 512 + n0);
                const f32x4 gt = acc[nt][mt];
                v2u w;
                w.x = pk2(bf_lo(z.x) * sigmoid_f(gt[0]) * bf_lo(zs.x), bf_hi(z.x) * sigmoid_f(gt[1]) * bf_hi(zs.x));
                w.y = pk2(bf_lo(z.y) * sigmoid_f(gt[2]) * bf_lo(zs.y), bf_hi(z.y) * sigmoid_f(gt[3]) * bf_hi(zs.y));
                *(GAS v2u*)(S1 + (size_t)(row0 + t) * 512 + n0) = w;
            }
    }
    __syncthreads();
}


constexpr int MPT_STRIDE = 272, MPT_WAVE = 32 * MPT_STRIDE;
__device__ __forceinline__ void mini_acc(f32x4 (&acc)[2][4], const bf16* A, int lda, const bf16* Bt, int ldb, int kbeg, int ksteps, int lane) {
    const int l16 = lane & 15, q4 = lane >> 4;
    for (int ks = 0; ks < ksteps; ++ks) {
        const int k = kbeg + 32 * ks + 8 * q4;
        bf16x8 af[2], bfr[4];
#pragma unroll
        for (int mt = 0; mt < 2; ++mt) af[mt] = *(const GAS bf16x8*)(A + (size_t)(16 * mt + l16) * lda + k);
#pragma unroll
        for (int nt = 0; nt < 4; ++nt) bfr[nt] = *(const GAS bf16x8*)(Bt + (size_t)(16 * nt + l16) * ldb + k);
#pragma unroll
        for (int mt = 0; mt < 2; ++mt)
#pragma unroll
            for (int nt = 0; nt < 4; ++nt) acc[mt][nt] = MFMA16(bfr[nt], af[mt], acc[mt][nt]);
    }
}
__device__ __forceinline__ f32x4 mini_reduce(LAS unsigned char* lds, const f32x4 (&acc)[2][4], int tid, int wave, int lane) {
    const int l16 = lane & 15, q4 = lane >> 4;
#pragma unroll
    for (int mt = 0; mt < 2; ++mt)
#pragma unroll
        for (int nt = 0; nt < 4; ++nt) *(LAS f32x4*)(lds + wave * MPT_WAVE + (16 * mt + l16) * MPT_STRIDE + (16 * nt + 4 * q4) * 4) = acc[mt][nt];
    __syncthreads();
    const int t = tid >> 4, n4 = (tid & 15) * 4;
    f32x4 s = {0.f, 0.f, 0.f, 0.f};
#pragma unroll
    for (int w = 0; w < NWAVES; ++w) s += *(const LAS f32x4*)(lds + w * MPT_WAVE + t * MPT_STRIDE + n4 * 4);
    __syncthreads();
    return s;
}
#define MINI_ZERO(acc) _Pragma("unroll") for (int _m = 0; _m < 2; ++_m) _Pragma("unroll") for (int _n = 0; _n < 4; ++_n) acc[_m][_n] = (f32x4){0.f, 0.f, 0.f, 0.f}
__device__ __forceinline__ void mini_merge(AP a, LAS unsigned char* lds, int item, int tid, int wave, int lane) {
    asm volatile("" : "+v"(tid), "+v"(lane));
    unsigned char* ws = a->ws;
    const int rb = item >> 4, cb = item & 15, r0 = MP + 32 * rb, n0 = 64 * cb;
    const bf16* AST = (const bf16*)(ws + WS_AST); const bf16* WST = (const bf16*)(ws + WS_WST);
    f32x4 ya[2][4], ys[2][4]; MINI_ZERO(ya); MINI_ZERO(ys);
    mini_acc(ya, AST + (size_t)r0 * 512, 512, WST + (size_t)n0 * 512, 512, wave * 64, 2, lane);
    mini_acc(ys, AST + (size_t)(M + r0) * 512, 512, WST + (size_t)(1024 + n0) * 512, 512, wave * 64, 2, lane);
    const bf16* GA = (const bf16*)(ws + WS_GA); const bf16* GS = (const bf16*)(ws + WS_GS);
    const int l16 = lane & 15, q4 = lane >> 4;
#pragma unroll
    for (int mt = 0; mt < 2; ++mt)
#pragma unroll
        for (int nt = 0; nt < 4; ++nt) {
            const size_t o = (size_t)(r0 + 16 * mt + l16) * DM + n0 + 16 * nt + 4 * q4;
            const v2u ga = *(const GAS v2u*)(GA + o), gs = *(const GAS v2u*)(GS + o);
            ya[mt][nt][0] = ya[mt][nt][0] * bf_lo(ga.x) + ys[mt][nt][0] * bf_lo(gs.x); ya[mt][nt][1] = ya[mt][nt][1] * bf_hi(ga.x) + ys[mt][nt][1] * bf_hi(gs.x);
            ya[mt][nt][2] = ya[mt][nt][2] * bf_lo(ga.y) + ys[mt][nt][2] * bf_lo(gs.y); ya[mt][nt][3] = ya[mt][nt][3] * bf_hi(ga.y) + ys[mt][nt][3] * bf_hi(gs.y);
        }
    const f32x4 v = mini_reduce(lds, ya, tid, wave, lane);
    const int t = tid >> 4, n4 = (tid & 15) * 4;
    v2u w; w.x = pk2(v[0], v[1]); w.y = pk2(v[2], v[3]);
    *(GAS v2u*)((bf16*)(ws + WS_XN) + (size_t)(r0 + t) * DM + n0 + n4) = w;
}
__device__ __forceinline__ void mini_h1_pp(AP a, LAS unsigned char* lds, int item, int tid, int wave, int lane) {
    asm volatile("" : "+v"(tid), "+v"(lane));
    unsigned char* ws = a->ws;
    const int rb = item >> 4, cb = item & 15, r0 = MP + 32 * rb, n0 = 64 * cb;
    const int t = tid >> 4, n4 = (tid & 15) * 4;
    {
        f32x4 acc[2][4]; MINI_ZERO(acc);
        mini_acc(acc, (const bf16*)(ws + WS_XN) + (size_t)r0 * DM, DM, (const bf16*)(ws + WS_WOUT) + (size_t)n0 * DM, DM, wave * 128, 4, lane);
        const f32x4 v = mini_reduce(lds, acc, tid, wave, lane);
        const size_t o = (size_t)(r0 + t) * DM + n0 + n4;
        const f32x4 h = *(const GAS f32x4*)(a->x_sample + (o - (size_t)MP * DM)) + v;
        *(GAS f32x4*)(a->out + o) = h;
        v2u w; w.x = pk2(h[0], h[1]); w.y = pk2(h[2], h[3]);
        *(GAS v2u*)((bf16*)(ws + WS_GA) + o) = w;
    }
    {
        f32x4 acc[2][4]; MINI_ZERO(acc);
        mini_acc(acc, (const bf16*)(ws + WS_P) + (size_t)r0 * PLE, PLE, (const bf16*)(ws + WS_WPP) + (size_t)n0 * PLE, PLE, wave * 32, 1, lane);
        const f32x4 v = mini_reduce(lds, acc, tid, wave, lane);
        v2u w; w.x = pk2(v[0], v[1]); w.y = pk2(v[2], v[3]);
        *(GAS v2u*)((bf16*)(ws + WS_GS) + (size_t)(r0 + t) * DM + n0 + n4) = w;
    }
}
__device__ __forceinline__ void mini_h2(AP a, LAS unsigned char* lds, int item, int tid, int wave, int lane) {
    asm volatile("" : "+v"(tid), "+v"(lane));
    unsigned char* ws = a->ws;
    const int rb = item >> 4, cb = item & 15, r0 = MP + 32 * rb, n0 = 64 * cb;
    const int t = tid >> 4, n4 = (tid & 15) * 4;
    f32x4 acc[2][4]; MINI_ZERO(acc);
    mini_acc(acc, (const bf16*)(ws + WS_GA) + (size_t)r0 * DM, DM, (const bf16*)(ws + WS_WPG) + (size_t)n0 * DM, DM, wave * 128, 4, lane);
    const f32x4 v = mini_reduce(lds, acc, tid, wave, lane);
    const size_t o = (size_t)(r0 + t) * DM + n0 + n4;
    const v2u pp = *(const GAS v2u*)((const bf16*)(ws + WS_GS) + o);
    f32x4 h = *(const GAS f32x4*)(a->out + o);
    h[0] += sigmoid_f(v[0]) * bf_lo(pp.x); h[1] += sigmoid_f(v[1]) * bf_hi(pp.x); h[2] += sigmoid_f(v[2]) * bf_lo(pp.y); h[3] += sigmoid_f(v[3]) * bf_hi(pp.y);
    *(GAS f32x4*)(a->out + o) = h;
    float sq = (h[0] * h[0] + h[1] * h[1]) + (h[2] * h[2] + h[3] * h[3]);
    sq += __shfl_xor(sq, 1); sq += __shfl_xor(sq, 2); sq += __shfl_xor(sq, 4); sq += __shfl_xor(sq, 8);
    if ((tid & 15) == 0) ((float*)(ws + WS_SSQ))[(size_t)(r0 + t) * 16 + cb] = sq;
}

__device__ __forceinline__ void final_norm_row(AP a, int m, int lane) {
    GAS f32x4* yr = (GAS f32x4*)(a->out + (size_t)m * DM) + lane; const GAS f32x4* gr = (const GAS f32x4*)a->fgain + lane;
    const float* sq = (const float*)(a->ws + WS_SSQ) + (size_t)m * 16;
    const f32x4 s0 = *(const GAS f32x4*)sq, s1 = *(const GAS f32x4*)(sq + 4), s2 = *(const GAS f32x4*)(sq + 8), s3 = *(const GAS f32x4*)(sq + 12);
    const float ss = ((s0[0] + s0[1]) + (s0[2] + s0[3])) + ((s1[0] + s1[1]) + (s1[2] + s1[3])) + ((s2[0] + s2[1]) + (s2[2] + s2[3])) + ((s3[0] + s3[1]) + (s3[2] + s3[3]));
    const float r = 1.f / sqrtf(ss * (1.f / DM) + EPS);
#pragma unroll
    for (int j = 0; j < 4; ++j) { const f32x4 v = yr[64 * j], g = gr[64 * j]; yr[64 * j] = v * r * g; }
}

__global__ void __launch_bounds__(NWAVES * 64, 2) mega_fwd(Args args) {
    extern __shared__ __attribute__((aligned(16))) unsigned char lds_raw[];
    LAS unsigned char* lds = (LAS unsigned char*)lds_raw;
    volatile LAS unsigned* MISC = (volatile LAS unsigned*)(lds + MISC_OFF);
    const int tid = threadIdx.x, lane = tid & 63, wave = __builtin_amdgcn_readfirstlane(tid >> 6);
    const int G = gridDim.x, bx = blockIdx.x;
    gu32* ctl; { AP ap = args_ptr(); ctl = (gu32*)(ap->ws + WS_CTL); }
    for (int u = tid; u < (LDS_BYTES - MISC_OFF) / 4; u += NWAVES * 64) ((LAS unsigned*)(lds + MISC_OFF))[u] = 0u;
    __syncthreads();
    XcdBarrier bar; bar.bar = (unsigned*)(ctl + CW_BAR); bar.x = 0; bar.st = nullptr;
    if (N_LAUNCHES == 1) bar = xcd_barrier_post((unsigned*)(ctl + CW_BAR), MISC + 8);
#define GRID_BAR() do { if (N_LAUNCHES == 1) xcd_barrier(bar); } while (0)
    int lo, hi; { AP ap = args_ptr(); lo = ap->ph_lo; hi = ap->ph_hi; }
#define IN(k) (lo <= (k) && (k) < hi)
#define BOTH(k) (IN(k) && IN((k) + 1))
#ifndef PROBE_DUP
#define PROBE_DUP 0
#endif
#define REPS(k) (1 + ((PROBE_DUP >> (k)) & 1))

    if (IN(0)) { for (int rep = 0; rep < REPS(0); ++rep) { p0_prologue(args_ptr(), lds, wave, lane); if (BOTH(0) || rep + 1 < REPS(0)) GRID_BAR(); } }

    if (IN(1)) { for (int rep = 0; rep < REPS(1); ++rep) {
        AP ap = args_ptr(); unsigned char* ws = ap->ws;
        pg8::Gemm g{(const pg8::bf16_t*)(ws + WS_XN), (const pg8::bf16_t*)(ws + WS_WIN), M, INW, DM};
        pg8::StaticOrder S; S.init(M, INW, G, bx);
        pg8::EpiIn E{ws, ap->out};
        pg8::gemm_phase<pg8::EpiIn, pg8::StaticOrder, true, true>(lds, g, S, E);
        if (BOTH(1) || rep + 1 < REPS(1)) GRID_BAR();
    } }

    if (IN(2)) { for (int rep = 0; rep < REPS(2); ++rep) {
        AP ap = args_ptr();
        for (int u = bx; u < 528; u += G) attn_unit(ap, lds, u, tid, wave, lane);
        for (int cr = bx; cr < 256; cr += G) ssm_local_unit(ap, lds, cr, wave, lane);
        if (BOTH(2) || rep + 1 < REPS(2)) GRID_BAR();
    } }

    if (IN(3)) { for (int rep = 0; rep < REPS(3); ++rep) {
        AP ap = args_ptr();
        for (int cr = bx; cr < 264; cr += G) ssm_full_unit(ap, lds, cr, tid, wave, lane);
        if (BOTH(3) || rep + 1 < REPS(3)) GRID_BAR();
    } }

    if (IN(4)) { for (int rep = 0; rep < REPS(4); ++rep) {
        AP ap = args_ptr(); unsigned char* ws = ap->ws;
        pg8::Gemm g{(const pg8::bf16_t*)(ws + WS_AST), (const pg8::bf16_t*)(ws + WS_WST), 2 * M, 2048, 512};
        pg8::PairOrder S; S.base.init(MP, DM, G, bx); S.dM = M / 256; S.dN = 4;
        pg8::EpiMerge E{ws};
        pg8::gemm_phase<pg8::EpiMerge, pg8::PairOrder, true, true>(lds, g, S, E);
        for (int it = bx; it < 256; it += G) mini_merge(ap, lds, it, tid, wave, lane);
        if (BOTH(4) || rep + 1 < REPS(4)) GRID_BAR();
    } }

    if (IN(5)) { for (int rep = 0; rep < REPS(5); ++rep) {
        AP ap = args_ptr(); unsigned char* ws = ap->ws;
        pg8::Gemm g{(const pg8::bf16_t*)(ws + WS_XN), (const pg8::bf16_t*)(ws + WS_WOUT), MP, DM, DM};
        pg8::StaticOrder S; S.init(MP, DM, G, bx);
        pg8::EpiH1 E{ap->x_prompt, ap->x_sample, ap->out, ws};
        pg8::gemm_phase<pg8::EpiH1, pg8::StaticOrder, true, true>(lds, g, S, E);
        for (int it = bx; it < 256; it += G) mini_h1_pp(ap, lds, it, tid, wave, lane);
        if (BOTH(5) || rep + 1 < REPS(5)) GRID_BAR();
    } }

    if (IN(6)) {
        AP ap = args_ptr(); unsigned char* ws = ap->ws;
        {
            pg8::Gemm g{(const pg8::bf16_t*)(ws + WS_P), (const pg8::bf16_t*)(ws + WS_WPP), MP, DM, PLE};
            pg8::StaticOrder S; S.init(MP, DM, G, bx);
            pg8::EpiPP E{ws};
            pg8::gemm_phase<pg8::EpiPP, pg8::StaticOrder, true, true>(lds, g, S, E);
        }
        {
            pg8::Gemm g{(const pg8::bf16_t*)(ws + WS_GA), (const pg8::bf16_t*)(ws + WS_WPG), MP, DM, DM};
            pg8::StaticOrder S; S.init(MP, DM, G, bx);
            pg8::EpiH2 E{ap->out, ws};
            pg8::gemm_phase<pg8::EpiH2, pg8::StaticOrder, true, true>(lds, g, S, E);
        }
        for (int it = bx; it < 256; it += G) mini_h2(ap, lds, it, tid, wave, lane);
        if (BOTH(6)) GRID_BAR();
    }

    if (IN(7)) {
        const int gw = bx * NWAVES + wave, NGW = G * NWAVES;
        AP ap = args_ptr();
        for (int m = gw; m < M; m += NGW) final_norm_row(ap, m, lane);
    }
#undef IN
#undef BOTH
}

extern "C" void kernel_launch(void* const* d_in, const int* in_sizes, int n_in, void* d_out, int out_size, void* d_ws, size_t ws_size, hipStream_t stream) {
    static int grid = 0;
    if (grid == 0) {
        if (n_in != 26 || (size_t)out_size != OUT_TOTAL || ws_size < WS_END) { fprintf(stderr, "kernel_launch: unexpected shapes (n_in %d, out %d, ws %zu); nothing launched\n", n_in, out_size, ws_size); grid = -1; return; }
        int dev = 0, cus = 0, per_cu = 0;
        if (hipGetDevice(&dev) != hipSuccess || hipDeviceGetAttribute(&cus, hipDeviceAttributeMultiprocessorCount, dev) != hipSuccess) { grid = -1; return; }
        if (hipFuncSetAttribute((const void*)mega_fwd, hipFuncAttributeMaxDynamicSharedMemorySize, LDS_BYTES) != hipSuccess) { fprintf(stderr, "kernel_launch: hipFuncSetAttribute failed\n"); grid = -1; return; }
        if (hipOccupancyMaxActiveBlocksPerMultiprocessor(&per_cu, (const void*)mega_fwd, NWAVES * 64, LDS_BYTES) != hipSuccess || per_cu < 1) { fprintf(stderr, "kernel_launch: occupancy query says %d blocks per CU\n", per_cu); per_cu = 1; }
        (void)hipGetLastError();
        grid = cus;
    }
    if (grid < 0) return;
    if (hipMemsetAsync((char*)d_ws + WS_CTL, 0, CTL_ZERO_BYTES, stream) != hipSuccess) { fprintf(stderr, "kernel_launch: memset failed\n"); return; }
    Args a{};
    const float** pa = (const float**)&a;
    for (int i = 0; i < 26; ++i) pa[i] = (const float*)d_in[i];
    a.out = (float*)d_out; a.ws = (unsigned char*)d_ws;
    for (int li = 0; li < N_LAUNCHES; ++li) {
        a.ph_lo = (N_LAUNCHES == 1) ? 0 : li; a.ph_hi = (N_LAUNCHES == 1) ? N_PHASES : li + 1;
        hipLaunchKernelGGL(mega_fwd, dim3(grid), dim3(NWAVES * 64), LDS_BYTES, stream, a);
        const hipError_t le = hipPeekAtLastError();
        if (le != hipSuccess) { fprintf(stderr, "kernel_launch: launch %d failed: %s\n", li, hipGetErrorName(le)); break; }
    }
}
```

Measured before the change: 620.1 us.

## Split SSM per-wave groups and move GLU matmul into separate tiled GEMM phase

Rewrites the SSM scan phases so each wave processes an independent (chunk, group) item, with a per-wave carry-in computation and register prefetch of B, A-powers and U inputs. The SSM output z is no longer kept in LDS. It is written to a global buffer, and the GLU projection plus gating runs as a new grid-wide GEMM phase with a fused epilogue. Also unrolls weight-transpose loads, processes two rows per wave in the RMSNorm prologue, and fully unrolls the mini-GEMM K loop. This adds an extra phase with a grid barrier and a global round-trip for z, in exchange for better load balance and using the tuned GEMM path.

```diff
diff --git a/kernel.hip b/kernel.hip
--- a/kernel.hip
+++ b/kernel.hip
@@ -35,6 +35,7 @@
 constexpr size_t WS_XN = 32 * MiB;
 constexpr size_t WS_P = 66 * MiB;
 constexpr size_t WS_Q = 75 * MiB;
+constexpr size_t WS_Z = WS_XN;
 constexpr size_t WS_K = 92 * MiB;
 constexpr size_t WS_V = 97 * MiB;
 constexpr size_t WS_ZA = 102 * MiB;
@@ -251,6 +252,29 @@
     }
 };
 
+
+struct EpiGLU {
+    static constexpr bool PERM = true, AFTER_DRAIN = false, CHAIN = false;
+    unsigned char* ws;
+    __device__ __forceinline__ void operator()(f32x4 (&acc)[2][2][4][2], const Unit& u, int wr, int wc, int fr, int fq) const {
+        const bf16_t* const Z = (const bf16_t*)(ws + WS_Z); const bf16_t* const ZS = (const bf16_t*)(ws + WS_ZS); bf16_t* const S1 = (bf16_t*)(ws + WS_AST) + (size_t)M * 512;
+        const int rowb = u.pm * BM + wr * 64 + fr, colb = u.pn * BM + wc * 32 + 8 * fq;
+#pragma unroll
+        for (int ai = 0; ai < 2; ++ai)
+#pragma unroll
+            for (int m = 0; m < 4; ++m) {
+                const size_t ro = (size_t)(rowb + ai * HALF + m * 16) * 512 + colb;
+#pragma unroll
+                for (int bj = 0; bj < 2; ++bj) {
+                    f32x4 z0, z1, s0, s1; unpack8(*(const u32x4*)(Z + ro + bj * HALF), z0, z1); unpack8(*(const u32x4*)(ZS + ro + bj * HALF), s0, s1);
+#pragma unroll
+                    for (int j = 0; j < 4; ++j) { z0[j] *= sigmoid_f(acc[ai][bj][m][0][j]) * s0[j]; z1[j] *= sigmoid_f(acc[ai][bj][m][1][j]) * s1[j]; }
+                    *(u32x4*)(S1 + ro + bj * HALF) = pack8(z0, z1);
+                }
+                asm volatile("" ::: "memory");
+            }
+    }
+};
 template <class Epi, class Sched, bool ALIGN_EPI = false, bool SP2 = false>
 __device__ __forceinline__ void gemm_phase(PG8_LAS unsigned char* lds, const Gemm g, const Sched& S, const Epi& E) {
     int tid = threadIdx.x; asm volatile("" : "+v"(tid));
@@ -380,7 +404,7 @@
 #ifndef MK_N_LAUNCHES
 #define MK_N_LAUNCHES 1
 #endif
-constexpr int N_PHASES = 8;
+constexpr int N_PHASES = 9;
 constexpr int N_LAUNCHES = MK_N_LAUNCHES;
 
 constexpr int RING_BYTES = 131072;
@@ -486,8 +510,11 @@
 }
 __device__ __forceinline__ void p0_transpose_item(const float* W, int K, int N, bf16* WT, int row_off, LAS float* scr, int item, int lane) {
     const int nblk = N / 32, kb = item / nblk, nb = item % nblk, k0 = 64 * kb, n0 = 32 * nb;
-#pragma unroll 8
-    for (int i = 0; i < 32; ++i) { const int kk = 2 * i + (lane >> 5); scr[kk * 33 + (lane & 31)] = W[(size_t)(k0 + kk) * N + n0 + (lane & 31)]; }
+    float wv[32];
+#pragma unroll
+    for (int i = 0; i < 32; ++i) wv[i] = W[(size_t)(k0 + 2 * i + (lane >> 5)) * N + n0 + (lane & 31)];
+#pragma unroll
+    for (int i = 0; i < 32; ++i) scr[(2 * i + (lane >> 5)) * 33 + (lane & 31)] = wv[i];
     LDS_WAIT(); asm volatile("" ::: "memory");
     const int c = lane & 7;
 #pragma unroll
@@ -553,13 +580,31 @@
         if (r < I_PG)  { p0_transpose_item(a->w_pg, 1024, 1024, (bf16*)(ws + WS_WPG), 0, scr, r, lane); continue; } r -= I_PG;
         p0_transpose_item(a->w_pp, 256, 1024, (bf16*)(ws + WS_WPP), 0, scr, r, lane);
     }
-    for (int m = gw; m < M; m += NGW) {
-        const float* xrow = m < MP ? a->x_prompt + (size_t)m * DM : a->x_sample + (size_t)(m - MP) * DM;
-        rms_row_to_bf16(xrow, a->norm_gain, (bf16*)(ws + WS_XN) + (size_t)m * DM, lane);
-        const float* prow = m < MP ? a->p_prompt + (size_t)m * PLE : a->p_sample + (size_t)(m - MP) * PLE;
-        const f32x4 pv = ((const GAS f32x4*)prow)[lane];
-        v2u o; o.x = pk2(pv.x, pv.y); o.y = pk2(pv.z, pv.w);
-        ((GAS v2u*)((bf16*)(ws + WS_P) + (size_t)m * PLE))[lane] = o;
+    for (int m0 = gw; m0 < M; m0 += 2 * NGW) {
+        const int m1 = m0 + NGW;
+        const float* xr0 = m0 < MP ? a->x_prompt + (size_t)m0 * DM : a->x_sample + (size_t)(m0 - MP) * DM;
+        const float* pr0 = m0 < MP ? a->p_prompt + (size_t)m0 * PLE : a->p_sample + (size_t)(m0 - MP) * PLE;
+        const bool two = m1 < M;
+        const int m1c = two ? m1 : m0;
+        const float* xr1 = m1c < MP ? a->x_prompt + (size_t)m1c * DM : a->x_sample + (size_t)(m1c - MP) * DM;
+        const float* pr1 = m1c < MP ? a->p_prompt + (size_t)m1c * PLE : a->p_sample + (size_t)(m1c - MP) * PLE;
+        f32x4 v0[4], v1[4];
+#pragma unroll
+        for (int j = 0; j < 4; ++j) { v0[j] = ((const GAS f32x4*)xr0)[lane + 64 * j]; v1[j] = ((const GAS f32x4*)xr1)[lane + 64 * j]; }
+        const f32x4 pv0 = ((const GAS f32x4*)pr0)[lane], pv1 = ((const GAS f32x4*)pr1)[lane];
+        float s0 = 0.f, s1 = 0.f;
+#pragma unroll
+        for (int j = 0; j < 4; ++j) { s0 += (v0[j].x * v0[j].x + v0[j].y * v0[j].y) + (v0[j].z * v0[j].z + v0[j].w * v0[j].w); s1 += (v1[j].x * v1[j].x + v1[j].y * v1[j].y) + (v1[j].z * v1[j].z + v1[j].w * v1[j].w); }
+        const float r0 = 1.f / sqrtf(wave_sum(s0) * (1.f / DM) + EPS), r1 = 1.f / sqrtf(wave_sum(s1) * (1.f / DM) + EPS);
+        GAS v2u* o0 = (GAS v2u*)((bf16*)(ws + WS_XN) + (size_t)m0 * DM) + lane; GAS v2u* o1 = (GAS v2u*)((bf16*)(ws + WS_XN) + (size_t)m1c * DM) + lane;
+#pragma unroll
+        for (int j = 0; j < 4; ++j) {
+            const f32x4 g = ((const GAS f32x4*)a->norm_gain)[lane + 64 * j];
+            v2u o; o.x = pk2(v0[j].x * r0 * g.x, v0[j].y * r0 * g.y); o.y = pk2(v0[j].z * r0 * g.z, v0[j].w * r0 * g.w); o0[64 * j] = o;
+            if (two) { v2u q; q.x = pk2(v1[j].x * r1 * g.x, v1[j].y * r1 * g.y); q.y = pk2(v1[j].z * r1 * g.z, v1[j].w * r1 * g.w); o1[64 * j] = q; }
+        }
+        { v2u o; o.x = pk2(pv0.x, pv0.y); o.y = pk2(pv0.z, pv0.w); ((GAS v2u*)((bf16*)(ws + WS_P) + (size_t)m0 * PLE))[lane] = o; }
+        if (two) { v2u o; o.x = pk2(pv1.x, pv1.y); o.y = pk2(pv1.z, pv1.w); ((GAS v2u*)((bf16*)(ws + WS_P) + (size_t)m1c * PLE))[lane] = o; }
     }
     for (int i = gt; i < 2 * 16384; i += NGT) {
         const int which = i >> 14, j = i & 16383, b = j >> 11, r = j & 2047;
@@ -727,34 +772,57 @@
     __syncthreads();
 }
 
+struct SsmPre { bf16x8 bb[4]; f32x4 ap[2][3]; bf16x8 uf[2]; };
+__device__ __forceinline__ void ssm_pre_load(SsmPre& P, AP a, int cr, int g, int lane) {
+    unsigned char* ws = a->ws;
+    const bf16* U = (const bf16*)(ws + WS_U); const bf16* Bb = (const bf16*)(ws + WS_SSMB); const float* apow = (const float*)(ws + WS_APOW);
+    const int p32 = lane & 31, h = lane >> 5, row0 = cr * 64;
+#pragma unroll
+    for (int nb = 0; nb < 4; ++nb) P.bb[nb] = *(const GAS bf16x8*)(Bb + (size_t)(g * 128 + nb * 32 + p32) * 16 + 8 * h);
+#pragma unroll
+    for (int pi = 0; pi < 2; ++pi) {
+        const GAS f32x4* ap = (const GAS f32x4*)(apow + (size_t)(g * 64 + pi * 32 + p32) * 12);
+        P.ap[pi][0] = ap[0]; P.ap[pi][1] = ap[1]; P.ap[pi][2] = ap[2];
+    }
+#pragma unroll
+    for (int tb = 0; tb < 2; ++tb) P.uf[tb] = *(const GAS bf16x8*)(U + (size_t)(row0 + tb * 32 + p32) * 512 + g * 16 + 8 * h);
+    __builtin_amdgcn_sched_barrier(0);
+}
+__device__ __forceinline__ float lane_swap32(float x) {
+    const unsigned u = __float_as_uint(x);
+    const auto r = __builtin_amdgcn_permlane32_swap(u, u, false, false);
+    return __uint_as_float((__builtin_amdgcn_mbcnt_hi(~0u, __builtin_amdgcn_mbcnt_lo(~0u, 0u)) & 32u) ? r[0] : r[1]);
+}
 template <bool FULL>
-__device__ __forceinline__ void ssm_group(AP a, LAS unsigned char* lds, int cr, int g, int wave, int lane) {
-    asm volatile("" : "+v"(lane));
+__device__ __forceinline__ void ssm_group(const SsmPre& P, AP a, LAS unsigned char* lds, int cr, int g, int wave, int lane, const float (&cy0r)[2], const float (&cy0i)[2]) {
     unsigned char* ws = a->ws;
-    const bf16* U = (const bf16*)(ws + WS_U); const bf16* Bb = (const bf16*)(ws + WS_SSMB); const bf16* Cm = (const bf16*)(ws + WS_SSMC);
-    const float* apow = (const float*)(ws + WS_APOW);
+    const bf16* U = (const bf16*)(ws + WS_U); const bf16* Cm = (const bf16*)(ws + WS_SSMC);
     const int p32 = lane & 31, h = lane >> 5, row0 = cr * 64;
     LAS unsigned char* Hl = lds + LDS_HL + wave * HL_WAVE;
-    const LAS float* Hp = (const LAS float*)(lds + LDS_HP);
-    bf16x8 bb[4];
-#pragma unroll
-    for (int nb = 0; nb < 4; ++nb) bb[nb] = *(const GAS bf16x8*)(Bb + (size_t)(g * 128 + nb * 32 + p32) * 16 + 8 * h);
     float A1r[2], A1i[2], A2r[2], A2i[2], A3r[2], A3i[2], A4r[2], A4i[2], A8r[2], A8i[2], cyr[2], cyi[2];
 #pragma unroll
     for (int pi = 0; pi < 2; ++pi) {
-        const f32x4* ap = (const f32x4*)(apow + (size_t)(g * 64 + pi * 32 + p32) * 12);
-        const f32x4 q0 = ap[0], q1 = ap[1], q2 = ap[2];
+        const f32x4 q0 = P.ap[pi][0], q1 = P.ap[pi][1], q2 = P.ap[pi][2];
         A1r[pi] = q0[0]; A1i[pi] = q0[1]; A2r[pi] = q0[2]; A2i[pi] = q0[3]; A3r[pi] = q1[0]; A3i[pi] = q1[1]; A4r[pi] = q1[2]; A4i[pi] = q1[3]; A8r[pi] = q2[0]; A8i[pi] = q2[1];
-        if (FULL) { cyr[pi] = Hp[g * 128 + pi * 32 + p32]; cyi[pi] = Hp[g * 128 + 64 + pi * 32 + p32]; } else { cyr[pi] = 0.f; cyi[pi] = 0.f; }
-    }
+        cyr[pi] = cy0r[pi]; cyi[pi] = cy0i[pi];
+    }
+    const bf16x8* bb = P.bb; const bf16x8* ufs = P.uf;
     bf16x8 cmf[4];
+    v2u uus[2][2]; f32x4 dsk = {0.f, 0.f, 0.f, 0.f};
+    const int t16 = lane & 15, q4 = lane >> 4, ch = g * 16 + 4 * q4;
     if (FULL) {
 #pragma unroll
-        for (int ks = 0; ks < 4; ++ks) cmf[ks] = *(const GAS bf16x8*)(Cm + (size_t)(g * 16 + (lane & 15)) * 128 + 32 * ks + 8 * (lane >> 4));
-    }
+        for (int ks = 0; ks < 4; ++ks) cmf[ks] = *(const GAS bf16x8*)(Cm + (size_t)(g * 16 + t16) * 128 + 32 * ks + 8 * q4);
+        dsk = *(const GAS f32x4*)(a->ssm_d + ch);
+#pragma unroll
+        for (int tb = 0; tb < 2; ++tb)
+#pragma unroll
+            for (int mt = 0; mt < 2; ++mt) uus[tb][mt] = *(const GAS v2u*)(U + (size_t)(row0 + tb * 32 + 16 * mt + t16) * 512 + ch);
+    }
+    __builtin_amdgcn_sched_barrier(0);
 #pragma unroll
     for (int tb = 0; tb < 2; ++tb) {
-        const bf16x8 uf = *(const GAS bf16x8*)(U + (size_t)(row0 + tb * 32 + p32) * 512 + g * 16 + 8 * h);
+        const bf16x8 uf = ufs[tb];
         f32x16 x[4];
 #pragma unroll
         for (int nb = 0; nb < 4; ++nb) {
@@ -780,7 +848,7 @@
 #pragma unroll
             for (int j = 0; j < 4; ++j) {
                 const float er = xr[4 * j + 3], ei = xi[4 * j + 3];
-                const float per = __shfl_xor(er, 32), pei = __shfl_xor(ei, 32);
+                const float per = lane_swap32(er), pei = lane_swap32(ei);
                 const float evr = h == 0 ? er : per, evi = h == 0 ? ei : pei;
                 const float odr = h == 0 ? per : er, odi = h == 0 ? pei : ei;
                 const float t4r = a4r * Cr - a4i * Ci + evr, t4i = a4r * Ci + a4i * Cr + evi;
@@ -804,10 +872,7 @@
             }
         }
         if (FULL) {
-            const bf16* ZSdummy = nullptr; (void)ZSdummy;
-            LAS unsigned char* Zl = lds + LDS_ZL;
-            const int t16 = lane & 15, q4 = lane >> 4, ch = g * 16 + 4 * q4;
-            const f32x4 dsk = *(const GAS f32x4*)(a->ssm_d + ch);
+            bf16* Zg = (bf16*)(ws + WS_Z);
 #pragma unroll
             for (int mt = 0; mt < 2; ++mt) {
                 f32x4 ya = {0.f, 0.f, 0.f, 0.f};
@@ -817,11 +882,11 @@
                     ya = MFMA16(cmf[ks], hb, ya);
                 }
                 const int t = tb * 32 + 16 * mt + t16;
-                const v2u uu = *(const GAS v2u*)(U + (size_t)(row0 + t) * 512 + ch);
+                const v2u uu = uus[tb][mt];
                 const float z0 = gelu_tanh_f(ya[0] + dsk[0] * bf_lo(uu.x)), z1 = gelu_tanh_f(ya[1] + dsk[1] * bf_hi(uu.x));
                 const float z2 = gelu_tanh_f(ya[2] + dsk[2] * bf_lo(uu.y)), z3 = gelu_tanh_f(ya[3] + dsk[3] * bf_hi(uu.y));
                 v2u w; w.x = pk2(z0, z1); w.y = pk2(z2, z3);
-                *(LAS v2u*)(Zl + t * ZL_STRIDE + ch * 2) = w;
+                *(GAS v2u*)(Zg + (size_t)(row0 + t) * 512 + ch) = w;
             }
         }
     }
@@ -843,104 +908,77 @@
     }
 }
 
-__device__ __forceinline__ void ssm_local_unit(AP a, LAS unsigned char* lds, int cr, int wave, int lane) {
-    for (int gi = 0; gi < 4; ++gi) ssm_group<false>(a, lds, cr, wave * 4 + gi, wave, lane);
-}
-
-__device__ __forceinline__ void ssm_full_unit(AP a, LAS unsigned char* lds, int cr, int tid, int wave, int lane) {
-    asm volatile("" : "+v"(tid), "+v"(lane));
+__device__ __forceinline__ void ssm_local_items(AP a, LAS unsigned char* lds, int wave, int lane) {
+    asm volatile("" : "+v"(lane));
+    const int gw = blockIdx.x * NWAVES + wave, NGW = gridDim.x * NWAVES;
+    const float z2[2] = {0.f, 0.f};
+    for (int i = gw; i < 256 * 32; i += NGW) {
+        SsmPre p0;
+        ssm_pre_load(p0, a, i >> 5, i & 31, lane);
+        ssm_group<false>(p0, a, lds, i >> 5, i & 31, wave, lane, z2, z2);
+    }
+}
+__device__ __forceinline__ void ssm_carry_in(AP a, int cr, int g, int lane, float (&hr)[2], float (&hi)[2]) {
     unsigned char* ws = a->ws;
-    const bool smp = cr >= 256; const int c = cr & 31, b = smp ? cr - 256 : cr >> 5, row0 = cr * 64;
-    LAS float* Hp = (LAS float*)(lds + LDS_HP);
-    const float* apow = (const float*)(ws + WS_APOW);
-    const float* Sl = (const float*)(ws + WS_SLOC);
-    {
-        float hr[4] = {0.f, 0.f, 0.f, 0.f}, hi[4] = {0.f, 0.f, 0.f, 0.f};
-        if (smp) {
-#pragma unroll
-            for (int i = 0; i < 4; ++i) { const int ci = tid + 512 * i; hr[i] = a->st_re[(size_t)b * 2048 + ci]; hi[i] = a->st_im[(size_t)b * 2048 + ci]; }
-        } else if (c > 0) {
-            float ar[4], ai[4];
-#pragma unroll
-            for (int i = 0; i < 4; ++i) { const int ci = tid + 512 * i; ar[i] = apow[(size_t)ci * 12 + 10]; ai[i] = apow[(size_t)ci * 12 + 11]; }
-            for (int j0 = 0; j0 < c; j0 += 8) {
-                float sr[8][4], si[8][4];
-#pragma unroll
-                for (int jj = 0; jj < 8; ++jj) {
-                    const int j = (j0 + jj < c) ? j0 + jj : c - 1;
-#pragma unroll
-                    for (int i = 0; i < 4; ++i) { const int ci = tid + 512 * i; const float* S = Sl + (size_t)((b * 32 + j) * 32 + (ci >> 6)) * 128 + (ci & 63); sr[jj][i] = S[0]; si[jj][i] = S[64]; }
+    const float* apow = (const float*)(ws + WS_APOW); const float* Sl = (const float*)(ws + WS_SLOC);
+    const int p32 = lane & 31, c = cr & 31;
+    hr[0] = hr[1] = hi[0] = hi[1] = 0.f;
+    if (cr >= 256) {
+#pragma unroll
+        for (int pi = 0; pi < 2; ++pi) { const size_t o = (size_t)((cr - 256) * 32 + g) * 64 + pi * 32 + p32; hr[pi] = a->st_re[o]; hi[pi] = a->st_im[o]; }
+    } else if (c > 0) {
+        float ar[2], ai[2];
+#pragma unroll
+        for (int pi = 0; pi < 2; ++pi) { const float* ap = apow + (size_t)(g * 64 + pi * 32 + p32) * 12; ar[pi] = ap[10]; ai[pi] = ap[11]; }
+        const float* S0 = Sl + (size_t)((cr - c) * 32 + g) * 128 + p32;
+        for (int j0 = 0; j0 < c; j0 += 8) {
+            float sr[8][2], si[8][2];
+#pragma unroll
+            for (int jj = 0; jj < 8; ++jj) {
+                const int j = (j0 + jj < c) ? j0 + jj : c - 1;
+#pragma unroll
+                for (int pi = 0; pi < 2; ++pi) { sr[jj][pi] = S0[(size_t)j * 4096 + pi * 32]; si[jj][pi] = S0[(size_t)j * 4096 + 64 + pi * 32]; }
+            }
+#pragma unroll
+            for (int jj = 0; jj < 8; ++jj) {
+                if (j0 + jj < c) {
+#pragma unroll
+                    for (int pi = 0; pi < 2; ++pi) { const float nr = ar[pi] * hr[pi] - ai[pi] * hi[pi] + sr[jj][pi], ni = ar[pi] * hi[pi] + ai[pi] * hr[pi] + si[jj][pi]; hr[pi] = nr; hi[pi] = ni; }
                 }
-#pragma unroll
-                for (int jj = 0; jj < 8; ++jj) {
-                    if (j0 + jj < c) {
-#pragma unroll
-                        for (int i = 0; i < 4; ++i) { const float nr = ar[i] * hr[i] - ai[i] * hi[i] + sr[jj][i], ni = ar[i] * hi[i] + ai[i] * hr[i] + si[jj][i]; hr[i] = nr; hi[i] = ni; }
-                    }
-                }
-            }
-        }
-#pragma unroll
-        for (int i = 0; i < 4; ++i) { const int ci = tid + 512 * i, g = ci >> 6, p = ci & 63; Hp[g * 128 + p] = hr[i]; Hp[g * 128 + 64 + p] = hi[i]; }
-    }
-    __syncthreads();
-    for (int gi = 0; gi < 4; ++gi) ssm_group<true>(a, lds, cr, wave * 4 + gi, wave, lane);
-    __syncthreads();
-    {
-        const bf16* Wg = (const bf16*)(ws + WS_WGLU); const bf16* ZS = (const bf16*)(ws + WS_ZS); bf16* S1 = (bf16*)(ws + WS_AST) + (size_t)M * 512;
-        LAS unsigned char* Zl = lds + LDS_ZL;
-        asm volatile("" : "+v"(lane));
-        const int t16 = lane & 15, q4 = lane >> 4;
-        f32x4 acc[4][4];
-#pragma unroll
-        for (int nt = 0; nt < 4; ++nt)
-#pragma unroll
-            for (int mt = 0; mt < 4; ++mt) acc[nt][mt] = (f32x4){0.f, 0.f, 0.f, 0.f};
-#pragma unroll 4
-        for (int ks = 0; ks < 16; ++ks) {
-            bf16x8 af[4], zf[4];
-#pragma unroll
-            for (int nt = 0; nt < 4; ++nt) af[nt] = *(const GAS bf16x8*)(Wg + (size_t)(64 * wave + 16 * nt + t16) * 512 + 32 * ks + 8 * q4);
-#pragma unroll
-            for (int mt = 0; mt < 4; ++mt) zf[mt] = *(const LAS bf16x8*)(Zl + (16 * mt + t16) * ZL_STRIDE + (32 * ks + 8 * q4) * 2);
-#pragma unroll
-            for (int nt = 0; nt < 4; ++nt)
-#pragma unroll
-                for (int mt = 0; mt < 4; ++mt) acc[nt][mt] = MFMA16(af[nt], zf[mt], acc[nt][mt]);
-        }
-#pragma unroll
-        for (int nt = 0; nt < 4; ++nt)
-#pragma unroll
-            for (int mt = 0; mt < 4; ++mt) {
-                const int n0 = 64 * wave + 16 * nt + 4 * q4, t = 16 * mt + t16;
-                const v2u z = *(const LAS v2u*)(Zl + t * ZL_STRIDE + n0 * 2);
-                const v2u zs = *(const GAS v2u*)(ZS + (size_t)(row0 + t) * 512 + n0);
-                const f32x4 gt = acc[nt][mt];
-                v2u w;
-                w.x = pk2(bf_lo(z.x) * sigmoid_f(gt[0]) * bf_lo(zs.x), bf_hi(z.x) * sigmoid_f(gt[1]) * bf_hi(zs.x));
-                w.y = pk2(bf_lo(z.y) * sigmoid_f(gt[2]) * bf_lo(zs.y), bf_hi(z.y) * sigmoid_f(gt[3]) * bf_hi(zs.y));
-                *(GAS v2u*)(S1 + (size_t)(row0 + t) * 512 + n0) = w;
-            }
-    }
-    __syncthreads();
-}
-
+            }
+        }
+    }
+}
+__device__ __forceinline__ void ssm_full_items(AP a, LAS unsigned char* lds, int wave, int lane) {
+    asm volatile("" : "+v"(lane));
+    const int gw = blockIdx.x * NWAVES + wave, NGW = gridDim.x * NWAVES;
+    for (int i = gw; i < 264 * 32; i += NGW) {
+        SsmPre p0; float hr[2], hi[2];
+        ssm_pre_load(p0, a, i >> 5, i & 31, lane);
+        ssm_carry_in(a, i >> 5, i & 31, lane, hr, hi);
+        ssm_group<true>(p0, a, lds, i >> 5, i & 31, wave, lane, hr, hi);
+    }
+}
 
 constexpr int MPT_STRIDE = 272, MPT_WAVE = 32 * MPT_STRIDE;
-__device__ __forceinline__ void mini_acc(f32x4 (&acc)[2][4], const bf16* A, int lda, const bf16* Bt, int ldb, int kbeg, int ksteps, int lane) {
+template <int KS>
+__device__ __forceinline__ void mini_acc(f32x4 (&acc)[2][4], const bf16* A, int lda, const bf16* Bt, int ldb, int kbeg, int lane) {
     const int l16 = lane & 15, q4 = lane >> 4;
-    for (int ks = 0; ks < ksteps; ++ks) {
+    bf16x8 af[KS][2], bfr[KS][4];
+#pragma unroll
+    for (int ks = 0; ks < KS; ++ks) {
         const int k = kbeg + 32 * ks + 8 * q4;
-        bf16x8 af[2], bfr[4];
-#pragma unroll
-        for (int mt = 0; mt < 2; ++mt) af[mt] = *(const GAS bf16x8*)(A + (size_t)(16 * mt + l16) * lda + k);
-#pragma unroll
-        for (int nt = 0; nt < 4; ++nt) bfr[nt] = *(const GAS bf16x8*)(Bt + (size_t)(16 * nt + l16) * ldb + k);
+#pragma unroll
+        for (int mt = 0; mt < 2; ++mt) af[ks][mt] = *(const GAS bf16x8*)(A + (size_t)(16 * mt + l16) * lda + k);
+#pragma unroll
+        for (int nt = 0; nt < 4; ++nt) bfr[ks][nt] = *(const GAS bf16x8*)(Bt + (size_t)(16 * nt + l16) * ldb + k);
+    }
+#pragma unroll
+    for (int ks = 0; ks < KS; ++ks)
 #pragma unroll
         for (int mt = 0; mt < 2; ++mt)
 #pragma unroll
-            for (int nt = 0; nt < 4; ++nt) acc[mt][nt] = MFMA16(bfr[nt], af[mt], acc[mt][nt]);
-    }
+            for (int nt = 0; nt < 4; ++nt) acc[mt][nt] = MFMA16(bfr[ks][nt], af[ks][mt], acc[mt][nt]);
 }
 __device__ __forceinline__ f32x4 mini_reduce(LAS unsigned char* lds, const f32x4 (&acc)[2][4], int tid, int wave, int lane) {
     const int l16 = lane & 15, q4 = lane >> 4;
@@ -963,8 +1001,8 @@
     const int rb = item >> 4, cb = item & 15, r0 = MP + 32 * rb, n0 = 64 * cb;
     const bf16* AST = (const bf16*)(ws + WS_AST); const bf16* WST = (const bf16*)(ws + WS_WST);
     f32x4 ya[2][4], ys[2][4]; MINI_ZERO(ya); MINI_ZERO(ys);
-    mini_acc(ya, AST + (size_t)r0 * 512, 512, WST + (size_t)n0 * 512, 512, wave * 64, 2, lane);
-    mini_acc(ys, AST + (size_t)(M + r0) * 512, 512, WST + (size_t)(1024 + n0) * 512, 512, wave * 64, 2, lane);
+    mini_acc<2>(ya, AST + (size_t)r0 * 512, 512, WST + (size_t)n0 * 512, 512, wave * 64, lane);
+    mini_acc<2>(ys, AST + (size_t)(M + r0) * 512, 512, WST + (size_t)(1024 + n0) * 512, 512, wave * 64, lane);
     const bf16* GA = (const bf16*)(ws + WS_GA); const bf16* GS = (const bf16*)(ws + WS_GS);
     const int l16 = lane & 15, q4 = lane >> 4;
 #pragma unroll
@@ -988,7 +1026,7 @@
     const int t = tid >> 4, n4 = (tid & 15) * 4;
     {
         f32x4 acc[2][4]; MINI_ZERO(acc);
-        mini_acc(acc, (const bf16*)(ws + WS_XN) + (size_t)r0 * DM, DM, (const bf16*)(ws + WS_WOUT) + (size_t)n0 * DM, DM, wave * 128, 4, lane);
+        mini_acc<4>(acc, (const bf16*)(ws + WS_XN) + (size_t)r0 * DM, DM, (const bf16*)(ws + WS_WOUT) + (size_t)n0 * DM, DM, wave * 128, lane);
         const f32x4 v = mini_reduce(lds, acc, tid, wave, lane);
         const size_t o = (size_t)(r0 + t) * DM + n0 + n4;
         const f32x4 h = *(const GAS f32x4*)(a->x_sample + (o - (size_t)MP * DM)) + v;
@@ -998,7 +1036,7 @@
     }
     {
         f32x4 acc[2][4]; MINI_ZERO(acc);
-        mini_acc(acc, (const bf16*)(ws + WS_P) + (size_t)r0 * PLE, PLE, (const bf16*)(ws + WS_WPP) + (size_t)n0 * PLE, PLE, wave * 32, 1, lane);
+        mini_acc<1>(acc, (const bf16*)(ws + WS_P) + (size_t)r0 * PLE, PLE, (const bf16*)(ws + WS_WPP) + (size_t)n0 * PLE, PLE, wave * 32, lane);
         const f32x4 v = mini_reduce(lds, acc, tid, wave, lane);
         v2u w; w.x = pk2(v[0], v[1]); w.y = pk2(v[2], v[3]);
         *(GAS v2u*)((bf16*)(ws + WS_GS) + (size_t)(r0 + t) * DM + n0 + n4) = w;
@@ -1010,7 +1048,7 @@
     const int rb = item >> 4, cb = item & 15, r0 = MP + 32 * rb, n0 = 64 * cb;
     const int t = tid >> 4, n4 = (tid & 15) * 4;
     f32x4 acc[2][4]; MINI_ZERO(acc);
-    mini_acc(acc, (const bf16*)(ws + WS_GA) + (size_t)r0 * DM, DM, (const bf16*)(ws + WS_WPG) + (size_t)n0 * DM, DM, wave * 128, 4, lane);
+    mini_acc<4>(acc, (const bf16*)(ws + WS_GA) + (size_t)r0 * DM, DM, (const bf16*)(ws + WS_WPG) + (size_t)n0 * DM, DM, wave * 128, lane);
     const f32x4 v = mini_reduce(lds, acc, tid, wave, lane);
     const size_t o = (size_t)(r0 + t) * DM + n0 + n4;
     const v2u pp = *(const GAS v2u*)((const bf16*)(ws + WS_GS) + o);
@@ -1045,12 +1083,10 @@
     if (N_LAUNCHES == 1) bar = xcd_barrier_post((unsigned*)(ctl + CW_BAR), MISC + 8);
 #define GRID_BAR() do { if (N_LAUNCHES == 1) xcd_barrier(bar); } while (0)
     int lo, hi; { AP ap = args_ptr(); lo = ap->ph_lo; hi = ap->ph_hi; }
-#define IN(k) (lo <= (k) && (k) < hi)
-#define BOTH(k) (IN(k) && IN((k) + 1))
-#ifndef PROBE_DUP
-#define PROBE_DUP 0
-#endif
-#define REPS(k) (1 + ((PROBE_DUP >> (k)) & 1))
+#define POS(k) ((k) <= 3 ? (k) : (k) == 8 ? 4 : (k) + 1)
+#define IN(k) (lo <= POS(k) && POS(k) < hi)
+#define BOTH(k) (IN(k) && lo <= POS(k) + 1 && POS(k) + 1 < hi)
+#define REPS(k) 1
 
     if (IN(0)) { for (int rep = 0; rep < REPS(0); ++rep) { p0_prologue(args_ptr(), lds, wave, lane); if (BOTH(0) || rep + 1 < REPS(0)) GRID_BAR(); } }
 
@@ -1066,15 +1102,24 @@
     if (IN(2)) { for (int rep = 0; rep < REPS(2); ++rep) {
         AP ap = args_ptr();
         for (int u = bx; u < 528; u += G) attn_unit(ap, lds, u, tid, wave, lane);
-        for (int cr = bx; cr < 256; cr += G) ssm_local_unit(ap, lds, cr, wave, lane);
+        ssm_local_items(ap, lds, wave, lane);
         if (BOTH(2) || rep + 1 < REPS(2)) GRID_BAR();
     } }
 
-    if (IN(3)) { for (int rep = 0; rep < REPS(3); ++rep) {
+    if (IN(3)) {
         AP ap = args_ptr();
-        for (int cr = bx; cr < 264; cr += G) ssm_full_unit(ap, lds, cr, tid, wave, lane);
-        if (BOTH(3) || rep + 1 < REPS(3)) GRID_BAR();
-    } }
+        ssm_full_items(ap, lds, wave, lane);
+        if (BOTH(3)) GRID_BAR();
+    }
+
+    if (IN(8)) {
+        AP ap = args_ptr(); unsigned char* ws = ap->ws;
+        pg8::Gemm g{(const pg8::bf16_t*)(ws + WS_Z), (const pg8::bf16_t*)(ws + WS_WGLU), M, 512, 512};
+        pg8::StaticOrder S; S.init(M, 512, G, bx);
+        pg8::EpiGLU E{ws};
+        pg8::gemm_phase<pg8::EpiGLU, pg8::StaticOrder, true, true>(lds, g, S, E);
+        if (BOTH(8)) GRID_BAR();
+    }
 
     if (IN(4)) { for (int rep = 0; rep < REPS(4); ++rep) {
         AP ap = args_ptr(); unsigned char* ws = ap->ws;
@@ -1123,6 +1168,9 @@
 #undef BOTH
 }
 
+#ifndef PROBE_EXTRA
+#define PROBE_EXTRA -1
+#endif
 extern "C" void kernel_launch(void* const* d_in, const int* in_sizes, int n_in, void* d_out, int out_size, void* d_ws, size_t ws_size, hipStream_t stream) {
     static int grid = 0;
     if (grid == 0) {
@@ -1142,8 +1190,10 @@
     a.out = (float*)d_out; a.ws = (unsigned char*)d_ws;
     for (int li = 0; li < N_LAUNCHES; ++li) {
         a.ph_lo = (N_LAUNCHES == 1) ? 0 : li; a.ph_hi = (N_LAUNCHES == 1) ? N_PHASES : li + 1;
-        hipLaunchKernelGGL(mega_fwd, dim3(grid), dim3(NWAVES * 64), LDS_BYTES, stream, a);
-        const hipError_t le = hipPeekAtLastError();
-        if (le != hipSuccess) { fprintf(stderr, "kernel_launch: launch %d failed: %s\n", li, hipGetErrorName(le)); break; }
-    }
-}
+        for (int rep = 0; rep < ((N_LAUNCHES > 1 && li == PROBE_EXTRA) ? 2 : 1); ++rep) {
+            hipLaunchKernelGGL(mega_fwd, dim3(grid), dim3(NWAVES * 64), LDS_BYTES, stream, a);
+            const hipError_t le = hipPeekAtLastError();
+            if (le != hipSuccess) { fprintf(stderr, "kernel_launch: launch %d failed: %s\n", li, hipGetErrorName(le)); break; }
+        }
+    }
+}
```

New measurement: 581.7 us. 1.07x faster.
